# Kernel optimization log

Hardware: AMD Instinct MI355X
Metric: run time of the kernel (lower is better)

## Reference

```python
"""One inference step (DEPTH = 4 layers) of a hybrid streaming encoder trunk, run for two request groups
that share all parameters.

Layer i uses token mixer (i mod 3): 0 = forgetting attention (FoX), 1 = stick-breaking attention,
2 = gated linear attention (GLA). In every layer the mixer heads run in parallel with 4 memory
cross-attention heads: one RMSNorm, one combined input projection whose columns are split among the
mixer groups and the memory-query group, and one output projection over the concatenated head outputs.
A squared-ReLU MLP follows every layer. A final RMSNorm closes the trunk. No positional encoding anywhere.

Inputs:
  x_prompt (BATCH, SEQ, D_MODEL), x_sample (DEC_BATCH, DEC_SEQ, D_MODEL)
  cache_fox_k, cache_fox_v (N_FOX, DEC_BATCH, PAST_LEN, 12, 128); cache_fox_logf (N_FOX, DEC_BATCH, PAST_LEN, 12)
  cache_sb_k, cache_sb_v (N_SB, DEC_BATCH, PAST_LEN, 12, 128)
  state_gla (N_GLA, DEC_BATCH, 4, 192, 384)
  cache_mem_k, cache_mem_v (DEPTH, DEC_BATCH, 256, 4, 128)
  mem_prompt (BATCH, 256, D_MODEL), then the weights.

Returns the tuple
  (y_prompt (BATCH, SEQ, D_MODEL), y_sample (DEC_BATCH, DEC_SEQ, D_MODEL),
   fox_k_p, fox_v_p (N_FOX, BATCH, SEQ, 12, 128), fox_logf_p (N_FOX, BATCH, SEQ, 12),
   sb_k_p, sb_v_p (N_SB, BATCH, SEQ, 12, 128), gla_state_p (N_GLA, BATCH, 4, 192, 384),
   mem_k_p, mem_v_p (DEPTH, BATCH, 256, 4, 128),
   fox_k_s, fox_v_s (N_FOX, DEC_BATCH, DEC_SEQ, 12, 128), fox_logf_s (N_FOX, DEC_BATCH, DEC_SEQ, 12),
   sb_k_s, sb_v_s (N_SB, DEC_BATCH, DEC_SEQ, 12, 128), gla_state_s (N_GLA, DEC_BATCH, 4, 192, 384))
"""
import jax, jax.numpy as jnp
from jax import lax
import numpy as np

D_MODEL = 2048
BATCH = 1
SEQ = 8192
DEPTH = 4
DEC_BATCH = 8
DEC_SEQ = 64
PAST_LEN = 1024

CHUNK = 64
Q_BLOCK = 128
N_MIXERS = 3
HEAD_DIM = 128
ATTN_HEADS = 12
ATTN_W = ATTN_HEADS * HEAD_DIM
N_MEM = 256
MEM_HEADS = 4
MEM_W = MEM_HEADS * HEAD_DIM
GLA_HEADS = 4
GLA_DK = 192
GLA_DV = 384
GLA_KW = GLA_HEADS * GLA_DK
GLA_VW = GLA_HEADS * GLA_DV
GLA_RANK = 16
GLA_GATE_TEMP = 16.0
D_FF = 4 * D_MODEL
RMS_EPS = 1e-6
FOX_COLS = (ATTN_W, ATTN_W, ATTN_W, ATTN_HEADS, MEM_W)
SB_COLS = (ATTN_W, ATTN_W, ATTN_W, MEM_W)
GLA_COLS = (GLA_KW, GLA_KW, GLA_VW, GLA_VW, GLA_RANK, MEM_W)
N_FOX = len(range(0, DEPTH, N_MIXERS))
N_SB = len(range(1, DEPTH, N_MIXERS))
N_GLA = len(range(2, DEPTH, N_MIXERS))


def rmsnorm(x, g):
    xf = x.astype(jnp.float32)
    y = xf * lax.rsqrt(jnp.mean(jnp.square(xf), axis=-1, keepdims=True) + RMS_EPS)
    return (y * g.astype(jnp.float32)).astype(x.dtype)


def split_cols(z, sizes):
    return jnp.split(z, [int(c) for c in np.cumsum(sizes)[:-1]], axis=-1)


def heads(a, n, d):
    return a.reshape(a.shape[0], a.shape[1], n, d)


def query_blocks(a, nb):
    return jnp.swapaxes(a.reshape(a.shape[0], nb, Q_BLOCK, *a.shape[2:]), 0, 1)


def unblock(a):
    return jnp.swapaxes(a, 0, 1).reshape(a.shape[1], -1, *a.shape[3:])


def fox_attend(q, k, v, fq, fk, q_pos, k_pos):
    s = jnp.einsum('bqhd,bkhd->bhqk', q, k, preferred_element_type=jnp.float32) * (HEAD_DIM ** -0.5)
    bias = jnp.swapaxes(fq, 1, 2)[:, :, :, None] - jnp.swapaxes(fk, 1, 2)[:, :, None, :]
    s = jnp.where(k_pos[None, :] <= q_pos[:, None], s + bias, -jnp.inf)
    p = jax.nn.softmax(s, axis=-1)
    return jnp.einsum('bhqk,bkhd->bqhd', p.astype(v.dtype), v)


def sb_attend(q, k, v, q_pos, k_pos):
    z = jnp.einsum('bqhd,bkhd->bhqk', q, k, preferred_element_type=jnp.float32) * (HEAD_DIM ** -0.5)
    mask = k_pos[None, :] < q_pos[:, None]
    sp = jnp.where(mask, jax.nn.softplus(z), 0.0)
    after = lax.cumsum(sp, axis=3, reverse=True) - sp
    a = jnp.where(mask, jnp.exp(jax.nn.log_sigmoid(z) - after), 0.0)
    return jnp.einsum('bhqk,bkhd->bqhd', a.astype(v.dtype), v)


def fox_mixer(h, w_in, b_f, past):
    B, T, _ = h.shape
    q, k, v, f_logit, q_mem = split_cols(h @ w_in, FOX_COLS)
    q, k, v = (heads(a, ATTN_HEADS, HEAD_DIM) for a in (q, k, v))
    logf = jax.nn.log_sigmoid((f_logit + b_f).astype(jnp.float32))
    if past is None:
        F = jnp.cumsum(logf, axis=1)
        pos = jnp.arange(T)
        nb = T // Q_BLOCK

        def block(args):
            qb, fb, pb = args
            return fox_attend(qb, k, v, fb, F, pb, pos)

        o = unblock(lax.map(block, (query_blocks(q, nb), query_blocks(F, nb), pos.reshape(nb, Q_BLOCK))))
    else:
        pk, pv, plogf = past
        P = pk.shape[1]
        F = jnp.cumsum(jnp.concatenate([plogf.astype(jnp.float32), logf], axis=1), axis=1)
        o = fox_attend(q, jnp.concatenate([pk, k], axis=1), jnp.concatenate([pv, v], axis=1),
                       F[:, P:], F, P + jnp.arange(T), jnp.arange(P + T))
    return o.reshape(B, T, ATTN_W), q_mem, (k, v, logf.astype(h.dtype))


def sb_mixer(h, w_in, past):
    B, T, _ = h.shape
    q, k, v, q_mem = split_cols(h @ w_in, SB_COLS)
    q, k, v = (heads(a, ATTN_HEADS, HEAD_DIM) for a in (q, k, v))
    if past is None:
        pos = jnp.arange(T)
        nb = T // Q_BLOCK

        def block(args):
            qb, pb = args
            return sb_attend(qb, k, v, pb, pos)

        o = unblock(lax.map(block, (query_blocks(q, nb), pos.reshape(nb, Q_BLOCK))))
    else:
        pk, pv = past
        P = pk.shape[1]
        o = sb_attend(q, jnp.concatenate([pk, k], axis=1), jnp.concatenate([pv, v], axis=1),
                      P + jnp.arange(T), jnp.arange(P + T))
    return o.reshape(B, T, ATTN_W), q_mem, (k, v)


def gla_recurrence(q, k, v, log_a, S0):
    B, T, H, dk = q.shape
    C = min(CHUNK, T)
    n = T // C
    causal = jnp.tril(jnp.ones((C, C), dtype=bool))[None, :, :, None, None]

    def chunks(a):
        return jnp.swapaxes(a.astype(jnp.float32).reshape(B, n, C, *a.shape[2:]), 0, 1)

    def step(S, xs):
        qc, kc, vc, gc = xs
        G = jnp.cumsum(gc, axis=1)
        o_inter = jnp.einsum('bthk,bhkv->bthv', qc * jnp.exp(G), S)
        decay = jnp.exp(jnp.where(causal, G[:, :, None] - G[:, None, :], -jnp.inf))
        A = jnp.einsum('bthk,bshk,btshk->bhts', qc, kc, decay)
        o_intra = jnp.einsum('bhts,bshv->bthv', A, vc)
        G_last = G[:, -1]
        S_new = jnp.exp(G_last)[..., None] * S + jnp.einsum(
            'bshk,bshv->bhkv', kc * jnp.exp(G_last[:, None] - G), vc)
        return S_new, o_inter + o_intra

    S, o = lax.scan(step, S0.astype(jnp.float32), (chunks(q), chunks(k), chunks(v), chunks(log_a)))
    return unblock(o), S.astype(S0.dtype)


def gla_mixer(h, w_in, w_gate2, b_gate, b_r, norm_g, S0):
    B, T, _ = h.shape
    q, k, v, r, g_low, q_mem = split_cols(h @ w_in, GLA_COLS)
    log_a = jax.nn.log_sigmoid((g_low @ w_gate2 + b_gate).astype(jnp.float32)) / GLA_GATE_TEMP
    o, S = gla_recurrence(heads(q, GLA_HEADS, GLA_DK) * (GLA_DK ** -0.5), heads(k, GLA_HEADS, GLA_DK),
                          heads(v, GLA_HEADS, GLA_DV), heads(log_a, GLA_HEADS, GLA_DK), S0)
    o = rmsnorm(o.astype(h.dtype), norm_g).reshape(B, T, GLA_VW) * jax.nn.silu(r + b_r)
    return o, q_mem, S


def memory_kv(mem, g, w_kv):
    B, M, _ = mem.shape
    mk, mv = jnp.split(rmsnorm(mem, g) @ w_kv, 2, axis=-1)
    return mk.reshape(B, M, MEM_HEADS, HEAD_DIM), mv.reshape(B, M, MEM_HEADS, HEAD_DIM)


def memory_attend(q_mem, mk, mv):
    B, T, _ = q_mem.shape
    q = heads(q_mem, MEM_HEADS, HEAD_DIM)
    s = jnp.einsum('bqhd,bmhd->bhqm', q, mk, preferred_element_type=jnp.float32) * (HEAD_DIM ** -0.5)
    p = jax.nn.softmax(s, axis=-1)
    return jnp.einsum('bhqm,bmhd->bqhd', p.astype(mv.dtype), mv).reshape(B, T, MEM_W)


def squared_relu_mlp(h, w_up, w_down):
    return jnp.square(jax.nn.relu(h @ w_up)) @ w_down


def setup_inputs(seed: int = 0) -> dict:
    key = jax.random.key(seed)
    ks = jax.random.split(key, 32)
    D = D_MODEL

    def nrm(i, shape, scale):
        return jax.random.normal(ks[i], shape, jnp.float32) * scale

    return {
        'x_prompt': nrm(0, (BATCH, SEQ, D), 1.0),
        'x_sample': nrm(1, (DEC_BATCH, DEC_SEQ, D), 1.0),
        'cache_fox_k': nrm(2, (N_FOX, DEC_BATCH, PAST_LEN, ATTN_HEADS, HEAD_DIM), 1.0),
        'cache_fox_v': nrm(3, (N_FOX, DEC_BATCH, PAST_LEN, ATTN_HEADS, HEAD_DIM), 1.0),
        'cache_fox_logf': jax.nn.log_sigmoid(2.0 + nrm(4, (N_FOX, DEC_BATCH, PAST_LEN, ATTN_HEADS), 1.0)),
        'cache_sb_k': nrm(5, (N_SB, DEC_BATCH, PAST_LEN, ATTN_HEADS, HEAD_DIM), 1.0),
        'cache_sb_v': nrm(6, (N_SB, DEC_BATCH, PAST_LEN, ATTN_HEADS, HEAD_DIM), 1.0),
        'state_gla': nrm(7, (N_GLA, DEC_BATCH, GLA_HEADS, GLA_DK, GLA_DV), 0.5),
        'cache_mem_k': nrm(8, (DEPTH, DEC_BATCH, N_MEM, MEM_HEADS, HEAD_DIM), 1.0),
        'cache_mem_v': nrm(9, (DEPTH, DEC_BATCH, N_MEM, MEM_HEADS, HEAD_DIM), 1.0),
        'mem_prompt': nrm(10, (BATCH, N_MEM, D), 1.0),
        'norm_mix_g': 1.0 + nrm(11, (DEPTH, D), 0.02),
        'norm_mlp_g': 1.0 + nrm(12, (DEPTH, D), 0.02),
        'norm_mem_g': 1.0 + nrm(13, (DEPTH, D), 0.02),
        'norm_final_g': 1.0 + nrm(14, (D,), 0.02),
        'w_mem_kv': nrm(15, (DEPTH, D, 2 * MEM_W), D ** -0.5),
        'w_in_fox': nrm(16, (N_FOX, D, sum(FOX_COLS)), D ** -0.5),
        'b_forget': jax.random.uniform(ks[17], (N_FOX, ATTN_HEADS), jnp.float32, 0.0, 4.0),
        'w_out_fox': nrm(18, (N_FOX, ATTN_W + MEM_W, D), (ATTN_W + MEM_W) ** -0.5),
        'w_in_sb': nrm(19, (N_SB, D, sum(SB_COLS)), D ** -0.5),
        'w_out_sb': nrm(20, (N_SB, ATTN_W + MEM_W, D), (ATTN_W + MEM_W) ** -0.5),
        'w_in_gla': nrm(21, (N_GLA, D, sum(GLA_COLS)), D ** -0.5),
        'w_gate2_gla': nrm(22, (N_GLA, GLA_RANK, GLA_KW), GLA_RANK ** -0.5),
        'b_gate_gla': nrm(23, (N_GLA, GLA_KW), 0.1),
        'b_outgate_gla': nrm(24, (N_GLA, GLA_VW), 0.02),
        'norm_gla_g': 1.0 + nrm(25, (N_GLA, GLA_HEADS, GLA_DV), 0.02),
        'w_out_gla': nrm(26, (N_GLA, GLA_VW + MEM_W, D), (GLA_VW + MEM_W) ** -0.5),
        'w_up': nrm(27, (DEPTH, D, D_FF), D ** -0.5),
        'w_down': nrm(28, (DEPTH, D_FF, D), D_FF ** -0.5),
    }


def reference(x_prompt, x_sample, cache_fox_k, cache_fox_v, cache_fox_logf, cache_sb_k, cache_sb_v,
              state_gla, cache_mem_k, cache_mem_v, mem_prompt, norm_mix_g, norm_mlp_g, norm_mem_g,
              norm_final_g, w_mem_kv, w_in_fox, b_forget, w_out_fox, w_in_sb, w_out_sb, w_in_gla,
              w_gate2_gla, b_gate_gla, b_outgate_gla, norm_gla_g, w_out_gla, w_up, w_down):

    def trunk(x, sample):
        fox_st, sb_st, gla_st, mem_st = [], [], [], []
        for i in range(DEPTH):
            kind, j = i % N_MIXERS, i // N_MIXERS
            h = rmsnorm(x, norm_mix_g[i])
            if sample:
                mk, mv = cache_mem_k[i], cache_mem_v[i]
            else:
                mk, mv = memory_kv(mem_prompt, norm_mem_g[i], w_mem_kv[i])
                mem_st.append((mk, mv))
            if kind == 0:
                past = (cache_fox_k[j], cache_fox_v[j], cache_fox_logf[j]) if sample else None
                o, q_mem, st = fox_mixer(h, w_in_fox[j], b_forget[j], past)
                fox_st.append(st)
                w_out = w_out_fox[j]
            elif kind == 1:
                past = (cache_sb_k[j], cache_sb_v[j]) if sample else None
                o, q_mem, st = sb_mixer(h, w_in_sb[j], past)
                sb_st.append(st)
                w_out = w_out_sb[j]
            else:
                S0 = state_gla[j] if sample else jnp.zeros((x.shape[0], GLA_HEADS, GLA_DK, GLA_DV), x.dtype)
                o, q_mem, st = gla_mixer(h, w_in_gla[j], w_gate2_gla[j], b_gate_gla[j], b_outgate_gla[j],
                                         norm_gla_g[j], S0)
                gla_st.append(st)
                w_out = w_out_gla[j]
            x = x + jnp.concatenate([o, memory_attend(q_mem, mk, mv)], axis=-1) @ w_out
            x = x + squared_relu_mlp(rmsnorm(x, norm_mlp_g[i]), w_up[i], w_down[i])
        return rmsnorm(x, norm_final_g), fox_st, sb_st, gla_st, mem_st

    y_prompt, fox_p, sb_p, gla_p, mem_p = trunk(x_prompt, False)
    y_sample, fox_s, sb_s, gla_s, _ = trunk(x_sample, True)

    def stack(sts, n):
        return jnp.stack([st[n] for st in sts])

    return (y_prompt, y_sample,
            stack(fox_p, 0), stack(fox_p, 1), stack(fox_p, 2),
            stack(sb_p, 0), stack(sb_p, 1), jnp.stack(gla_p),
            stack(mem_p, 0), stack(mem_p, 1),
            stack(fox_s, 0), stack(fox_s, 1), stack(fox_s, 2),
            stack(sb_s, 0), stack(sb_s, 1), jnp.stack(gla_s))
```

## Files before the change

### kernel.hip

```cpp
#include <hip/hip_runtime.h>
#include <hip/hip_bf16.h>
#include <cstdio>
#include <cstdint>

#define MK_PER_PHASE 0
#ifndef MK_PER_PHASE
#define MK_PER_PHASE 0
#endif

constexpr int DM = 2048, TP = 8192, TS = 512, MT = TP + TS, NB = 8, CSEQ = 64, PAST = 1024, SKS = PAST + CSEQ;
constexpr int HD = 128, NH = 12, AW = NH * HD, MEMW = 512, NMEM = 256, MH = 4;
constexpr int GH = 4, GDK = 192, GDV = 384, GKW = GH * GDK, GVW = GH * GDV, GRANK = 16;
constexpr int DFF = 8192, ZLD = 5376, NLAYER = 4;
constexpr int NCHUNK = TP / 64 + NB;
constexpr float RMS_EPS = 1e-6f;

constexpr size_t O_YP = 0;
constexpr size_t O_YS = O_YP + (size_t)TP * DM;
constexpr size_t O_FKP = O_YS + (size_t)TS * DM;
constexpr size_t O_FVP = O_FKP + (size_t)2 * TP * AW;
constexpr size_t O_FLP = O_FVP + (size_t)2 * TP * AW;
constexpr size_t O_SKP = O_FLP + (size_t)2 * TP * NH;
constexpr size_t O_SVP = O_SKP + (size_t)TP * AW;
constexpr size_t O_GSP = O_SVP + (size_t)TP * AW;
constexpr size_t O_MKP = O_GSP + (size_t)GH * GDK * GDV;
constexpr size_t O_MVP = O_MKP + (size_t)NLAYER * NMEM * MEMW;
constexpr size_t O_FKS = O_MVP + (size_t)NLAYER * NMEM * MEMW;
constexpr size_t O_FVS = O_FKS + (size_t)2 * TS * AW;
constexpr size_t O_FLS = O_FVS + (size_t)2 * TS * AW;
constexpr size_t O_SKS = O_FLS + (size_t)2 * TS * NH;
constexpr size_t O_SVS = O_SKS + (size_t)TS * AW;
constexpr size_t O_GSS = O_SVS + (size_t)TS * AW;
constexpr size_t O_END = O_GSS + (size_t)NB * GH * GDK * GDV;

constexpr size_t al256(size_t x) { return (x + 255) & ~(size_t)255; }
constexpr size_t WS_CTL = 0, CTL_BYTES = 2u << 20;
constexpr size_t WS_WIN = CTL_BYTES;
constexpr size_t WS_WOUT = WS_WIN + (size_t)NLAYER * ZLD * DM * 2;
constexpr size_t WS_WUP = WS_WOUT + (size_t)NLAYER * DM * DM * 2;
constexpr size_t WS_WDN = WS_WUP + (size_t)NLAYER * DFF * DM * 2;
constexpr size_t WS_WMKV = WS_WDN + (size_t)NLAYER * DM * DFF * 2;
constexpr size_t WS_X = WS_WMKV + (size_t)NLAYER * 1024 * DM * 2;
constexpr size_t WS_XB = WS_X + (size_t)MT * DM * 4;
constexpr size_t WS_Z = WS_XB + (size_t)MT * DM * 2;
constexpr size_t WS_OC = WS_Z + (size_t)MT * ZLD * 2;
constexpr size_t WS_U = WS_OC + (size_t)MT * DM * 2;
constexpr size_t WS_GU = WS_U + (size_t)MT * DFF * 2;
constexpr size_t WS_GDEC = WS_GU + (size_t)NCHUNK * GH * GDV * GDK * 4;
constexpr size_t WS_KVF = al256(WS_GDEC + (size_t)NCHUNK * GH * GDK * 4);
constexpr size_t KVS_ONE = (size_t)NB * SKS * AW * 2;
constexpr size_t WS_KVS = WS_KVF + 4 * KVS_ONE;
constexpr size_t WS_MEMC = WS_KVS + 2 * KVS_ONE;
constexpr size_t MEMC_ONE = (size_t)NB * NMEM * MEMW * 2;
constexpr size_t WS_MEMH = WS_MEMC + 8 * MEMC_ONE;
constexpr size_t WS_MKVB = WS_MEMH + (size_t)NLAYER * NMEM * DM * 2;
constexpr size_t WS_RSS = WS_MKVB + (size_t)NLAYER * NMEM * 1024 * 2;
constexpr size_t WS_END = WS_RSS + (size_t)2 * MT * 32 * 4;

constexpr int CW_BAR = 4096;
constexpr int CW_QUEUE = 8192;
constexpr int CW_KQ = 12288;
constexpr int CW_QQ = 16384;

constexpr int LDS_WORK = 136 * 1024;
constexpr int MISC_OFF = LDS_WORK;
constexpr int LDS_BYTES = 147456;

#define GAS __attribute__((address_space(1)))
#define LAS __attribute__((address_space(3)))
typedef unsigned short bf16_t;
typedef unsigned u32x4 __attribute__((ext_vector_type(4)));
typedef unsigned u32x2 __attribute__((ext_vector_type(2)));
typedef float f32x4 __attribute__((ext_vector_type(4)));
typedef float f32x2 __attribute__((ext_vector_type(2)));
typedef float f32x16 __attribute__((ext_vector_type(16)));
typedef short bf16x8 __attribute__((ext_vector_type(8)));
typedef short s16x4 __attribute__((ext_vector_type(4)));
#define LDS_WAIT() asm volatile("s_waitcnt lgkmcnt(0)" ::: "memory")
#define VM_WAIT() asm volatile("s_waitcnt vmcnt(0)" ::: "memory")
#define SBAR() __builtin_amdgcn_sched_barrier(0)
__device__ __forceinline__ unsigned cvtpk(float lo, float hi) { unsigned r; asm volatile("v_cvt_pk_bf16_f32 %0, %1, %2" : "=v"(r) : "v"(lo), "v"(hi)); return r; }
__device__ __forceinline__ float bf2f(unsigned short b) { return __uint_as_float((unsigned)b << 16); }
__device__ __forceinline__ u32x4 pack8u(f32x4 a, f32x4 b) { u32x4 w = {cvtpk(a[0], a[1]), cvtpk(a[2], a[3]), cvtpk(b[0], b[1]), cvtpk(b[2], b[3])}; return w; }
__device__ __forceinline__ bf16x8 pack8(f32x4 a, f32x4 b) { u32x4 w = pack8u(a, b); return *reinterpret_cast<bf16x8*>(&w); }
__device__ __forceinline__ float wave_sum(float v) {
#pragma unroll
    for (int o = 1; o < 64; o <<= 1) v += __shfl_xor(v, o);
    return v;
}
__device__ __forceinline__ float log_sigmoidf(float x) { return fminf(x, 0.f) - log1pf(expf(-fabsf(x))); }
__device__ __forceinline__ int opaque_tid_w(int wave) { int l; asm volatile("v_mbcnt_lo_u32_b32 %0, -1, 0\n\tv_mbcnt_hi_u32_b32 %0, -1, %0" : "=v"(l)); return wave * 64 + l; }
#define opaque_tid() opaque_tid_w(g_wave)
template <class T> __device__ __forceinline__ T* launder_s(T* p) { asm volatile("" : "+s"(p)); return p; }
#define XB_TMO      128
#define XB_XCNT(j)  (256  + 64 * (j))
#define XB_XSUB(j)  (1280 + 64 * (j))
#define XB_XGEN(j)  (2304 + 64 * (j))
#define XB_TOP      3328
#define XB_TOPGEN   3392
#define XCD_BAR_WORDS 3456
#define XB_SPIN_CAP (1u << 18)
__device__ __forceinline__ unsigned xb_ld(unsigned* p)              { return __hip_atomic_load(p, __ATOMIC_RELAXED, __HIP_MEMORY_SCOPE_AGENT); }
__device__ __forceinline__ unsigned xb_add(unsigned* p, unsigned v) { return __hip_atomic_fetch_add(p, v, __ATOMIC_RELAXED, __HIP_MEMORY_SCOPE_AGENT); }
__device__ __forceinline__ unsigned xb_xcc_id() { return (unsigned)__builtin_amdgcn_s_getreg((3 << 11) | 20) & 0xFu; }
#define XB_SPIN(cond, bar) do { unsigned _sp = 0; while (cond) { __builtin_amdgcn_s_sleep(1); \
    if ((++_sp & 255u) == 0u) { if (xb_ld(&(bar)[XB_TMO])) break; if (_sp > XB_SPIN_CAP) { atomicAdd(&(bar)[XB_TMO], 1u); break; } } } } while (0)
struct XcdBarrier { unsigned* bar; unsigned x; volatile LAS unsigned* st; };
__device__ __forceinline__ XcdBarrier xcd_barrier_post(unsigned* bar, volatile LAS unsigned* st) {
    XcdBarrier b; b.bar = bar; b.x = xb_xcc_id(); b.st = st;
    if (threadIdx.x == 0) (void)xb_add(&bar[XB_XCNT(b.x)], 1u);
    return b;
}
__device__ __forceinline__ void xcd_barrier_complete(unsigned* bar, unsigned x, unsigned& nloc, unsigned& nx) {
    const unsigned G = gridDim.x * gridDim.y * gridDim.z;
    unsigned sum, cnt, mine, sp = 0u;
    for (;;) {
        sum = 0u; cnt = 0u; mine = 0u;
#pragma unroll
        for (unsigned j = 0; j < 16; ++j) { const unsigned c = xb_ld(&bar[XB_XCNT(j)]); sum += c; cnt += (c > 0u) ? 1u : 0u; mine = (j == x) ? c : mine; }
        if (sum == G) break;
        __builtin_amdgcn_s_sleep(1);
        if ((++sp & 255u) == 0u) { if (xb_ld(&bar[XB_TMO])) break; if (sp > XB_SPIN_CAP) { atomicAdd(&bar[XB_TMO], 1u); break; } }
    }
    nloc = mine > 0u ? mine : 1u; nx = cnt > 0u ? cnt : 1u;
}
__device__ __forceinline__ void xcd_barrier(const XcdBarrier& b) {
    asm volatile("s_waitcnt vmcnt(0)" ::: "memory");
    __syncthreads();
    if (threadIdx.x == 0) {
        unsigned* bar = b.bar;
        __builtin_amdgcn_s_waitcnt(0);
        unsigned nloc = b.st[0], nx = b.st[1];
        if (nloc == 0u) { xcd_barrier_complete(bar, b.x, nloc, nx); b.st[0] = nloc; b.st[1] = nx; }
        const unsigned old = xb_add(&bar[XB_XSUB(b.x)], 1u);
        const unsigned gen = old / nloc;
        if (old + 1u == (gen + 1u) * nloc) {
            __builtin_amdgcn_fence(__ATOMIC_RELEASE, "agent");
            asm volatile("s_waitcnt vmcnt(0)" ::: "memory");
            const unsigned og = xb_add(&bar[XB_TOP], 1u);
            const unsigned tg = og / nx;
            if (og + 1u == (tg + 1u) * nx) xb_add(&bar[XB_TOPGEN], 1u);
            else XB_SPIN(xb_ld(&bar[XB_TOPGEN]) == tg, bar);
            __builtin_amdgcn_fence(__ATOMIC_ACQUIRE, "agent");
            xb_add(&bar[XB_XGEN(b.x)], 1u);
            asm volatile("s_waitcnt vmcnt(0)" ::: "memory");
        } else {
            XB_SPIN(xb_ld(&bar[XB_XGEN(b.x)]) == gen, bar);
            __builtin_amdgcn_fence(__ATOMIC_ACQUIRE, "agent");
            asm volatile("s_waitcnt vmcnt(0)" ::: "memory");
        }
    }
    __syncthreads();
}

namespace pg8 {
constexpr int BM = 256, BK = 64, HALF = 128, HTB = HALF * BK * 2, STAGE_BYTES = 8 * HTB, NXCD = 8, WGM = 8;
__host__ __device__ __forceinline__ int lds_byte(int r, int c) { const int st = (r >> 4) * 2 + (c >> 5), rr = r & 15, cc = c & 31, ob = rr * 64 + cc * 2; return st * 1024 + (ob ^ (((ob >> 9) & 1) << 5)); }
__host__ __device__ __forceinline__ void stage_rc(int b, int& R, int& C) { const int st = b / 1024, sb = b % 1024, swz = sb ^ (((sb >> 9) & 1) << 5); R = (st >> 1) * 16 + swz / 64; C = (st & 1) * 32 + (swz % 64) / 2; }
__host__ __device__ __forceinline__ int perm32(int rho) { const int n = rho >> 4, i = rho & 15; return 8 * (i >> 2) + 4 * n + (i & 3); }

struct Unit { int pm, pn, g; const char* A; const char* B; };

struct Sched {
    int nM, nN, nwg, G, c, nextra;
    const char* A; const char* B; size_t tA, tB;
    const char* Ae; const char* Be; size_t tAe, tBe;
    __device__ __forceinline__ bool next(int i, Unit& u) const {
        const long L = (long)i * G + c; if (L >= nwg + nextra) return false;
        if (L >= nwg) { const int e = (int)(L - nwg); u.g = 1 + (e >> 2); u.pm = 0; u.pn = e & 3; u.A = Ae + (size_t)(e >> 2) * tAe; u.B = Be + (size_t)e * tBe; return true; }
        int wgid = (int)L; { const int q = nwg / NXCD, r = nwg % NXCD, xcd = wgid % NXCD, off = wgid / NXCD; wgid = (xcd < r ? xcd * (q + 1) : r * (q + 1) + (xcd - r) * q) + off; }
        const int nig = WGM * nN, gid = wgid / nig, fm = gid * WGM, gsz = (nM - fm) < WGM ? (nM - fm) : WGM;
        u.pm = fm + ((wgid % nig) % gsz); u.pn = (wgid % nig) / gsz; u.g = 0; u.A = A + (size_t)u.pm * tA; u.B = B + (size_t)u.pn * tB; return true;
    }
};

__device__ __forceinline__ void row_rstd8(const float* rss, int row0, int fq, float (&rs)[2][4]) {
    f32x4 a[2][4], b[2][4];
#pragma unroll
    for (int ai = 0; ai < 2; ++ai)
#pragma unroll
        for (int m = 0; m < 4; ++m) { const f32x4* p = (const f32x4*)(rss + (size_t)(row0 + ai * HALF + m * 16) * 32 + fq * 8); a[ai][m] = p[0]; b[ai][m] = p[1]; }
#pragma unroll
    for (int ai = 0; ai < 2; ++ai)
#pragma unroll
        for (int m = 0; m < 4; ++m) { const f32x4 v = a[ai][m] + b[ai][m]; float s = (v[0] + v[1]) + (v[2] + v[3]); s += __shfl_xor(s, 16); s += __shfl_xor(s, 32); rs[ai][m] = rsqrtf(s * (1.0f / DM) + RMS_EPS); }
}
struct EpiIn {
    static constexpr bool PERM = true, AFTER_DRAIN = false;
    bf16_t* z; const float* rss; float* out; bf16_t* kvb; bf16_t* mkvb; const float* bfg; unsigned* ctl; int kind, j;
    __device__ __forceinline__ void operator()(const f32x4 (&acc)[2][2][4][2], const Unit& u, int wr, int wc, int fr, int fq) const {
        const int row0 = u.pm * BM + wr * 64 + fr, colt = u.pn * BM, col0 = colt + wc * 32 + 8 * fq;
        if (u.g != 0) {
            const int e = u.g - 1; const bool isv = colt >= MEMW; float* of = out + (isv ? O_MVP : O_MKP) + (size_t)e * NMEM * MEMW; bf16_t* ob = mkvb + (size_t)e * NMEM * 1024;
#pragma unroll
            for (int ai = 0; ai < 2; ++ai)
#pragma unroll
                for (int m = 0; m < 4; ++m) { const int row = row0 + ai * HALF + m * 16;
#pragma unroll
                    for (int bj = 0; bj < 2; ++bj) { const int c = col0 + bj * HALF; const f32x4 v0 = acc[ai][bj][m][0], v1 = acc[ai][bj][m][1];
                        *(u32x4*)(ob + (size_t)row * 1024 + c) = pack8u(v0, v1);
                        float* o = of + (size_t)row * MEMW + (c - (isv ? MEMW : 0)); *(f32x4*)o = v0; *(f32x4*)(o + 4) = v1; } }
            return;
        }
        float rs[2][4]; row_rstd8(rss, row0, fq, rs);
        const bool kt = kind != 2 && colt >= AW && colt < 2 * AW, vt = kind != 2 && colt >= 2 * AW && colt < 3 * AW, smp = u.pm >= TP / BM;
        const int cbase = kt ? AW : 2 * AW;
        const size_t ocache = kind == 0 ? (smp ? (kt ? O_FKS : O_FVS) + (size_t)j * TS * AW : (kt ? O_FKP : O_FVP) + (size_t)j * TP * AW) : (smp ? (kt ? O_SKS : O_SVS) : (kt ? O_SKP : O_SVP));
        float* oc = out + ocache; bf16_t* kvs = kvb + (kt ? 0 : KVS_ONE / 2);
        const bool lft = kind == 0 && colt == 5120 && wc == 0 && fq < 2;
        float* lfo = out + (smp ? O_FLS + (size_t)j * TS * NH : O_FLP + (size_t)j * TP * NH);
        const bool nrm = kind == 0 && !smp && colt < 2 * AW;
        float nmx[2] = {0.f, 0.f};
#pragma unroll
        for (int ai = 0; ai < 2; ++ai)
#pragma unroll
            for (int m = 0; m < 4; ++m) { const int row = row0 + ai * HALF + m * 16, rr = smp ? row - TP : row; const float sc = rs[ai][m];
#pragma unroll
                for (int bj = 0; bj < 2; ++bj) { const int c = col0 + bj * HALF; const f32x4 v0 = acc[ai][bj][m][0] * sc, v1 = acc[ai][bj][m][1] * sc; const u32x4 w = pack8u(v0, v1);
                    *(u32x4*)(z + (size_t)row * ZLD + c) = w;
                    if (nrm) { float q = (v0[0] * v0[0] + v0[1] * v0[1]) + (v0[2] * v0[2] + v0[3] * v0[3]) + (v1[0] * v1[0] + v1[1] * v1[1]) + (v1[2] * v1[2] + v1[3] * v1[3]);
                        q += __shfl_xor(q, 16); q += __shfl_xor(q, 32); nmx[bj] = fmaxf(nmx[bj], q); }
                    if (kt || vt) { const int cc = c - cbase; float* o = oc + (size_t)rr * AW + cc; *(f32x4*)o = v0; *(f32x4*)(o + 4) = v1;
                        if (smp) *(u32x4*)(kvs + ((size_t)(rr >> 6) * SKS + PAST + (rr & 63)) * AW + cc) = w; }
                    if (lft && bj == 0) {
                        float* o = lfo + (size_t)rr * NH;
#pragma unroll
                        for (int e = 0; e < 8; ++e) { const int h = 8 * fq + e; if (h < NH) o[h] = log_sigmoidf((e < 4 ? v0[e & 3] : v1[e & 3]) + bfg[h]); } } } }
        if (nrm) {
#pragma unroll
            for (int bj = 0; bj < 2; ++bj) { float q = nmx[bj]; q = fmaxf(q, __shfl_xor(q, 1)); q = fmaxf(q, __shfl_xor(q, 2)); q = fmaxf(q, __shfl_xor(q, 4)); q = fmaxf(q, __shfl_xor(q, 8));
                if (fr == 0 && fq == 0) { const bool isq = colt < AW; const int h = (colt - (isq ? 0 : AW)) / HD + bj;
                    unsigned* t = isq ? ctl + CW_QQ + ((j * 32 + u.pm) * NH + h) * 4 + wc : ctl + CW_KQ + j * 64 + h * 4 + wc;
                    __hip_atomic_fetch_max(t, __float_as_uint(q), __ATOMIC_RELAXED, __HIP_MEMORY_SCOPE_AGENT); } }
        }
    }
};
struct EpiRes {
    static constexpr bool PERM = true, AFTER_DRAIN = false;
    float* x; bf16_t* xb; float* rss;
    __device__ __forceinline__ void operator()(const f32x4 (&acc)[2][2][4][2], const Unit& u, int wr, int wc, int fr, int fq) const {
        const int row0 = u.pm * BM + wr * 64 + fr, col0 = u.pn * BM + wc * 32 + 8 * fq;
#pragma unroll
        for (int ai = 0; ai < 2; ++ai)
#pragma unroll
            for (int m = 0; m < 4; ++m) { const int row = row0 + ai * HALF + m * 16; float ss = 0.f;
#pragma unroll
                for (int bj = 0; bj < 2; ++bj) { float* p = x + (size_t)row * DM + col0 + bj * HALF;
                    const f32x4 a = *(const f32x4*)p + acc[ai][bj][m][0], b = *(const f32x4*)(p + 4) + acc[ai][bj][m][1];
                    *(f32x4*)p = a; *(f32x4*)(p + 4) = b; *(u32x4*)(xb + (size_t)row * DM + col0 + bj * HALF) = pack8u(a, b);
                    ss += (a[0] * a[0] + a[1] * a[1]) + (a[2] * a[2] + a[3] * a[3]) + (b[0] * b[0] + b[1] * b[1]) + (b[2] * b[2] + b[3] * b[3]); }
                ss += __shfl_xor(ss, 16); ss += __shfl_xor(ss, 32);
                if (fq == 0) rss[(size_t)row * 32 + u.pn * 4 + wc] = ss;
                if (m & 1) asm volatile("" ::: "memory"); }
    }
};
struct EpiUp {
    static constexpr bool PERM = true, AFTER_DRAIN = false;
    bf16_t* o; const float* rss;
    __device__ __forceinline__ void operator()(const f32x4 (&acc)[2][2][4][2], const Unit& u, int wr, int wc, int fr, int fq) const {
        const int row0 = u.pm * BM + wr * 64 + fr, col0 = u.pn * BM + wc * 32 + 8 * fq;
        float rs[2][4]; row_rstd8(rss, row0, fq, rs);
#pragma unroll
        for (int ai = 0; ai < 2; ++ai)
#pragma unroll
            for (int m = 0; m < 4; ++m) { const int row = row0 + ai * HALF + m * 16; const float sc = rs[ai][m];
#pragma unroll
                for (int bj = 0; bj < 2; ++bj) { f32x4 v0 = acc[ai][bj][m][0] * sc, v1 = acc[ai][bj][m][1] * sc;
#pragma unroll
                    for (int e = 0; e < 4; ++e) { const float a = fmaxf(v0[e], 0.f), b = fmaxf(v1[e], 0.f); v0[e] = a * a; v1[e] = b * b; }
                    *(u32x4*)(o + (size_t)row * DFF + col0 + bj * HALF) = pack8u(v0, v1); } }
    }
};

struct SchedSplit {
    int S, nu, G, c; const char* A; const char* B; size_t tA, tB, kbytes;
    __device__ __forceinline__ bool next(int i, Unit& u) const {
        const int e = i * G + c; if (e >= nu) return false;
        const int tile = e / S, sp = e - tile * S; u.pm = TP / BM + (tile >> 3); u.pn = tile & 7; u.g = sp;
        u.A = A + (size_t)u.pm * tA + (size_t)sp * kbytes; u.B = B + (size_t)u.pn * tB + (size_t)sp * kbytes; return true;
    }
};
struct EpiPart {
    static constexpr bool PERM = true, AFTER_DRAIN = false;
    float* part;
    __device__ __forceinline__ void operator()(const f32x4 (&acc)[2][2][4][2], const Unit& u, int wr, int wc, int fr, int fq) const {
        const int row0 = (u.pm - TP / BM) * BM + wr * 64 + fr, col0 = u.pn * BM + wc * 32 + 8 * fq; float* base = part + (size_t)u.g * TS * DM;
#pragma unroll
        for (int ai = 0; ai < 2; ++ai)
#pragma unroll
            for (int m = 0; m < 4; ++m) { const int row = row0 + ai * HALF + m * 16;
#pragma unroll
                for (int bj = 0; bj < 2; ++bj) { float* p = base + (size_t)row * DM + col0 + bj * HALF; *(f32x4*)p = acc[ai][bj][m][0]; *(f32x4*)(p + 4) = acc[ai][bj][m][1]; } }
    }
};

template <class Epi, class Sch>
__device__ __forceinline__ void gemm_phase(LAS unsigned char* lds, const int K, const int lda, const int ldb, const Sch& S, const Epi& E, const int tid) {
    const int wid = __builtin_amdgcn_readfirstlane(tid >> 6), lane = tid & 63, wr = wid >> 2, wc = wid & 3, fr = lane & 15, fq = lane >> 4;
    const int nt = K / BK;
    unsigned voffA[2], voffB[2];
#pragma unroll
    for (int i = 0; i < 2; ++i) { int R, C; stage_rc(tid * 16 + i * 8192, R, C); const int Rb = Epi::PERM ? ((R & ~31) + perm32(R & 31)) : R;
        voffA[i] = (unsigned)(R * lda + C) * 2u; voffB[i] = (unsigned)(Rb * ldb + C) * 2u; }
    const size_t kstep = (size_t)(BK * 2);
    const size_t hstepA = (size_t)HALF * lda * 2, hstepB = (size_t)HALF * ldb * 2;
    const unsigned ldsw = (unsigned)wid * 1024u;
    const int aoff = lds_byte(wr * 64 + fr, fq * 8), boff = lds_byte(wc * 32 + fr, fq * 8);
#define PG8_SA(b, h) (((b) * 2 + (h)) * HTB)
#define PG8_SB(b, h) ((4 + (b) * 2 + (h)) * HTB)
#define PG8_STAGE(bufoff, gbase, voff) do { _Pragma("unroll") for (int _i = 0; _i < 2; ++_i) \
        __builtin_amdgcn_global_load_lds((const unsigned*)((const char*)(gbase) + (voff)[_i]), (LAS unsigned*)(lds + (bufoff) + ldsw + _i * 8192), 16, 0, 0); } while (0)
#define PG8_LDA(dst, b, h) do { _Pragma("unroll") for (int m = 0; m < 4; ++m) _Pragma("unroll") for (int k = 0; k < 2; ++k) dst[m][k] = *(const LAS bf16x8*)(lds + PG8_SA(b, h) + aoff + m * 2048 + k * 1024); } while (0)
#define PG8_LDB(dst, b, h) do { _Pragma("unroll") for (int n = 0; n < 2; ++n) _Pragma("unroll") for (int k = 0; k < 2; ++k) dst[n][k] = *(const LAS bf16x8*)(lds + PG8_SB(b, h) + boff + n * 2048 + k * 1024); } while (0)
#define PG8_MMA(ai, bj, At, Bt) do { __builtin_amdgcn_s_setprio(1); _Pragma("unroll") for (int m = 0; m < 4; ++m) _Pragma("unroll") for (int n = 0; n < 2; ++n) _Pragma("unroll") for (int k = 0; k < 2; ++k) \
        acc[ai][bj][m][n] = __builtin_amdgcn_mfma_f32_16x16x32_bf16(Bt[n][k], At[m][k], acc[ai][bj][m][n], 0, 0, 0); __builtin_amdgcn_s_setprio(0); } while (0)
#define PG8_WAIT_V(n) asm volatile("s_waitcnt vmcnt(" #n ")" ::: "memory")
#define PG8_WAIT_L(n) asm volatile("s_waitcnt lgkmcnt(" #n ")" ::: "memory")
#define PG8_BAR __builtin_amdgcn_s_barrier()
#define PG8_SCHED __builtin_amdgcn_sched_barrier(0)
    Unit cur, nxt; int ui = 0;
    if (!S.next(0, cur)) return;
    f32x4 acc[2][2][4][2];
#pragma unroll
    for (int a = 0; a < 2; ++a)
#pragma unroll
        for (int b = 0; b < 2; ++b)
#pragma unroll
            for (int m = 0; m < 4; ++m)
#pragma unroll
                for (int n = 0; n < 2; ++n) acc[a][b][m][n] = (f32x4){0.f, 0.f, 0.f, 0.f};
    bf16x8 At[4][2], B0[2][2], B1[2][2];
    const char* cA = cur.A; const char* cB = cur.B;
    PG8_STAGE(PG8_SB(0, 0), cB, voffB); PG8_STAGE(PG8_SB(0, 1), cB + hstepB, voffB); PG8_STAGE(PG8_SA(0, 0), cA, voffA); PG8_STAGE(PG8_SA(0, 1), cA + hstepA, voffA);
    if (wr == 1) PG8_BAR;
    PG8_WAIT_V(2); PG8_BAR;
    PG8_STAGE(PG8_SB(1, 0), cB + kstep, voffB); PG8_STAGE(PG8_SA(1, 0), cA + kstep, voffA); PG8_STAGE(PG8_SB(1, 1), cB + hstepB + kstep, voffB);
    PG8_WAIT_V(6); PG8_BAR;
    for (;;) {
        const bool has_next = S.next(ui + 1, nxt);
        const char* nA = has_next ? nxt.A : cA; const char* nB = has_next ? nxt.B : cB;
        for (int t = 0; t < nt; t += 2) {
            const bool last = (t == nt - 2);
            const char* a1 = cA + (size_t)(t + 1) * kstep;
            const char* a2 = last ? nA : cA + (size_t)(t + 2) * kstep; const char* b2 = last ? nB : cB + (size_t)(t + 2) * kstep;
            const char* a3 = a2 + kstep; const char* b3 = b2 + kstep;
            PG8_LDB(B0, 0, 0); PG8_LDB(B1, 0, 1); PG8_SCHED; PG8_LDA(At, 0, 0); PG8_STAGE(PG8_SA(1, 1), a1 + hstepA, voffA);
            PG8_WAIT_V(8); PG8_WAIT_L(0); PG8_BAR; PG8_MMA(0, 0, At, B0); PG8_MMA(0, 1, At, B1); PG8_BAR; PG8_SCHED;
            PG8_LDA(At, 0, 1); PG8_STAGE(PG8_SB(0, 0), b2, voffB); PG8_STAGE(PG8_SB(0, 1), b2 + hstepB, voffB); PG8_STAGE(PG8_SA(0, 0), a2, voffA);
            PG8_WAIT_V(8); PG8_WAIT_L(0); PG8_BAR; PG8_MMA(1, 0, At, B0); PG8_MMA(1, 1, At, B1); PG8_BAR; PG8_SCHED;
            PG8_LDB(B0, 1, 0); PG8_LDB(B1, 1, 1); PG8_SCHED; PG8_LDA(At, 1, 0); PG8_STAGE(PG8_SA(0, 1), a2 + hstepA, voffA);
            PG8_WAIT_V(8); PG8_WAIT_L(0); PG8_BAR; PG8_MMA(0, 0, At, B0); PG8_MMA(0, 1, At, B1); PG8_BAR; PG8_SCHED;
            PG8_LDA(At, 1, 1); PG8_STAGE(PG8_SB(1, 0), b3, voffB); PG8_STAGE(PG8_SB(1, 1), b3 + hstepB, voffB); PG8_STAGE(PG8_SA(1, 0), a3, voffA);
            PG8_WAIT_V(8); PG8_WAIT_L(0); PG8_BAR; PG8_MMA(1, 0, At, B0); PG8_MMA(1, 1, At, B1); PG8_BAR; PG8_SCHED;
        }
        if (wr == 0) PG8_BAR;
        E(acc, cur, wr, wc, fr, fq);
        if (!has_next) break;
#pragma unroll
        for (int a = 0; a < 2; ++a)
#pragma unroll
            for (int b = 0; b < 2; ++b)
#pragma unroll
                for (int m = 0; m < 4; ++m)
#pragma unroll
                    for (int n = 0; n < 2; ++n) acc[a][b][m][n] = (f32x4){0.f, 0.f, 0.f, 0.f};
        cur = nxt; cA = nA; cB = nB; ++ui;
        if (wr == 1) PG8_BAR;
    }
    PG8_WAIT_V(0);
    PG8_BAR;
#undef PG8_SA
#undef PG8_SB
#undef PG8_STAGE
#undef PG8_LDA
#undef PG8_LDB
#undef PG8_MMA
#undef PG8_WAIT_V
#undef PG8_WAIT_L
#undef PG8_BAR
#undef PG8_SCHED
}
}

namespace att {
constexpr float SCALE = 0.08838834764831845f;
constexpr float THR = 8.f;
constexpr int NW = 8, QBLK = 32, KVBLK = 64, QB = NW * QBLK, D = 128;
constexpr int SHM_V = KVBLK * D * 2, SHM_K = KVBLK * D * 2;
constexpr int ATT_LDS = 2 * SHM_V + 2 * SHM_K + NW * 64 * 4;
constexpr int BOS_OFF = ATT_LDS;
constexpr int BOS_BYTES = 8192 * 4;
constexpr int SCR_OFF = BOS_OFF + 2 * BOS_BYTES;
constexpr int WINF = 1 << 30;
static_assert(SCR_OFF + 256 <= LDS_WORK, "attention LDS map");

#define KSWZ(row, colB) ((row) * 256 + ((colB) ^ (((row) & 7) << 4)))
__device__ __forceinline__ int v_st(int k, int c) { const int kk = (k & ~0xC) | ((k & 4) << 1) | ((k & 8) >> 1); return ((kk >> 3) * 4 + (c >> 5)) * 512 + ((kk & 7) * 32 + (c & 31)) * 2; }
__device__ __forceinline__ int v_rd_base(int lane) { return ((lane & 3) << 3) | (((lane >> 2) & 3) << 6) | (((lane >> 4) & 1) << 5) | (((lane >> 5) & 1) << 8); }
constexpr int v_rd_off(int d0, int ks, int half) { return d0 * 512 + ks * 4096 + half * 2048; }
__device__ __forceinline__ int crow(int r, int hi) { return (r & 3) + 8 * (r >> 2) + 4 * hi; }
__device__ __forceinline__ bf16x8 load8(const bf16_t* p) { return *reinterpret_cast<const bf16x8*>(p); }

__device__ __forceinline__ void mask_tile(f32x16& p0, f32x16& p1, int dq, unsigned W) {
    const float NEG = -__builtin_inff();
#pragma unroll
    for (int r = 0; r < 16; ++r) {
        const int c = (r & 3) + 8 * (r >> 2);
        if ((unsigned)(dq - c) >= W) p0[r] = NEG;
        if ((unsigned)(dq - c - 32) >= W) p1[r] = NEG;
    }
}
__device__ __forceinline__ void partialSM(f32x16& p0, f32x16& p1, float& m_reg, float& mn, float& alpha) {
    float pmax = p0[0]; for (int r = 1; r < 16; ++r) pmax = fmaxf(pmax, p0[r]); for (int r = 0; r < 16; ++r) pmax = fmaxf(pmax, p1[r]);
    { auto rr = __builtin_amdgcn_permlane32_swap(__float_as_uint(pmax), __float_as_uint(pmax), false, false);
      pmax = fmaxf(__uint_as_float(rr[0]), __uint_as_float(rr[1])); }
    constexpr float C2 = 1.4426950408889634f * SCALE;
    if (__builtin_expect(__all((pmax - m_reg) * SCALE <= THR), 1)) { mn = m_reg; alpha = 1.f; }
    else { mn = fmaxf(m_reg, pmax); alpha = __builtin_amdgcn_exp2f((m_reg - mn) * C2); m_reg = mn; }
    const float mnL = -mn * C2;
    for (int r = 0; r < 16; ++r) p0[r] = fmaf(p0[r], C2, mnL); for (int r = 0; r < 16; ++r) p1[r] = fmaf(p1[r], C2, mnL);
    for (int r = 0; r < 16; ++r) p0[r] = __builtin_amdgcn_exp2f(p0[r]);
}
#define PK4(P, B_, OUT) do { unsigned a0 = cvtpk(P[B_+0], P[B_+1]), a1 = cvtpk(P[B_+2], P[B_+3]);                          \
        unsigned b0 = cvtpk(P[B_+4], P[B_+5]), b1 = cvtpk(P[B_+6], P[B_+7]);                                             \
        auto r0 = __builtin_amdgcn_permlane32_swap(a0, b0, false, false); auto r1 = __builtin_amdgcn_permlane32_swap(a1, b1, false, false); \
        u32x4 w = {r0[0], r1[0], r0[1], r1[1]}; OUT = *reinterpret_cast<bf16x8*>(&w); } while (0)
__device__ __forceinline__ void finishSM(f32x16& p0, f32x16& p1, float alpha, float& l_reg, bf16x8& pa0, bf16x8& pa1, bf16x8& pa2, bf16x8& pa3) {
    for (int r = 0; r < 16; ++r) p1[r] = __builtin_amdgcn_exp2f(p1[r]);
    float ps = 0; for (int r = 0; r < 16; ++r) ps += p0[r]; for (int r = 0; r < 16; ++r) ps += p1[r];
    { auto rr = __builtin_amdgcn_permlane32_swap(__float_as_uint(ps), __float_as_uint(ps), false, false);
      ps = __uint_as_float(rr[0]) + __uint_as_float(rr[1]); }
    l_reg = l_reg * alpha + ps;
    PK4(p0, 0, pa0); PK4(p0, 8, pa1); PK4(p1, 0, pa2); PK4(p1, 8, pa3);
}
template <int KB, bool BIAS>
__device__ __forceinline__ void qkt(f32x16& p0, f32x16& p1, const char* K_lds, int r32, int hi, const bf16x8* qr, const float* bk) {
    if constexpr (BIAS) {
#pragma unroll
        for (int i = 0; i < 4; ++i) { const f32x4 a = *(const f32x4*)(bk + 8 * i), b = *(const f32x4*)(bk + 32 + 8 * i);
            p0[4 * i] = a[0]; p0[4 * i + 1] = a[1]; p0[4 * i + 2] = a[2]; p0[4 * i + 3] = a[3];
            p1[4 * i] = b[0]; p1[4 * i + 1] = b[1]; p1[4 * i + 2] = b[2]; p1[4 * i + 3] = b[3]; }
    } else { p0 = f32x16{}; p1 = f32x16{}; }
    const char* kb[4];
#pragma unroll
    for (int dd = 0; dd < 4; ++dd) kb[dd] = K_lds + KB * SHM_K + KSWZ(r32, (dd * 16 + hi * 8) * 2);
#pragma unroll
    for (int d0 = 0; d0 < 8; ++d0) { const char* a = kb[d0 & 3] + (d0 >> 2) * 128;
        bf16x8 b0 = *reinterpret_cast<const bf16x8*>(a);
        bf16x8 b1 = *reinterpret_cast<const bf16x8*>(a + 32 * 256);
        p0 = __builtin_amdgcn_mfma_f32_32x32x16_bf16(b0, qr[d0], p0, 0, 0, 0);
        p1 = __builtin_amdgcn_mfma_f32_32x32x16_bf16(b1, qr[d0], p1, 0, 0, 0); }
}
template <int VB>
__device__ __forceinline__ void pv_tile(f32x16* o, int vb0, bf16x8 pa0, bf16x8 pa1, bf16x8 pa2, bf16x8 pa3) {
#define TRRD(dst, off) asm volatile("ds_read_b64_tr_b16 %0, %1 offset:%2" : "=&v"(dst) : "v"(vb0), "i"(off) : "memory")
#define PV_D0(d0) do { s16x4 l0, l1, l2, l3, h0, h1, h2, h3; constexpr int b_ = VB * SHM_V + v_rd_off(d0, 0, 0); \
        TRRD(l0, b_); TRRD(h0, b_ + 2048); TRRD(l1, b_ + 4096); TRRD(h1, b_ + 6144); TRRD(l2, b_ + 8192); TRRD(h2, b_ + 10240); TRRD(l3, b_ + 12288); TRRD(h3, b_ + 14336); \
        asm volatile("s_waitcnt lgkmcnt(0)" ::: "memory"); SBAR();   \
        o[d0] = __builtin_amdgcn_mfma_f32_32x32x16_bf16(pa0, (bf16x8){l0[0], l0[1], l0[2], l0[3], h0[0], h0[1], h0[2], h0[3]}, o[d0], 0, 0, 0);   \
        o[d0] = __builtin_amdgcn_mfma_f32_32x32x16_bf16(pa1, (bf16x8){l1[0], l1[1], l1[2], l1[3], h1[0], h1[1], h1[2], h1[3]}, o[d0], 0, 0, 0);   \
        o[d0] = __builtin_amdgcn_mfma_f32_32x32x16_bf16(pa2, (bf16x8){l2[0], l2[1], l2[2], l2[3], h2[0], h2[1], h2[2], h2[3]}, o[d0], 0, 0, 0);   \
        o[d0] = __builtin_amdgcn_mfma_f32_32x32x16_bf16(pa3, (bf16x8){l3[0], l3[1], l3[2], l3[3], h3[0], h3[1], h3[2], h3[3]}, o[d0], 0, 0, 0); } while (0)
    PV_D0(0); PV_D0(1); PV_D0(2); PV_D0(3);
#undef PV_D0
#undef TRRD
}

struct Blk { const bf16_t* Q; const bf16_t* K; const bf16_t* V; bf16_t* O; int ldq, ldkv, ldo; int P0, skv, nrows; int bmode; const float* lf0; int n0; const float* lf1;
             const unsigned* qq; const unsigned* kq; int jlo, bsel; };
struct Seam { bf16x8 qr[8]; bf16x8 st_v0, st_v1, st_k0, st_k1; };
__device__ __forceinline__ int blk_jhi(const Blk& b) { int j = (b.P0 + QB - 1) / KVBLK + 1; const int m = b.skv / KVBLK; return j > m ? m : j; }

__device__ __forceinline__ void prepare_bias(Blk& b, char* lds, int g_wave) {
    const int tid = opaque_tid();
    float* bos = (float*)(lds + BOS_OFF + b.bsel * BOS_BYTES); float* scr = (float*)(lds + SCR_OFF);
    const int nk = blk_jhi(b) * KVBLK, lane = tid & 63, wid = tid >> 6;
    b.jlo = 0;
    if (b.bmode == 0) { for (int k = tid; k < nk; k += 512) bos[k] = 0.f; __syncthreads(); return; }
    float v[16]; float tot = 0.f; const int k0 = tid * 16; const bool in = k0 < nk;
#pragma unroll
    for (int i = 0; i < 16; ++i) { const int k = k0 + i; v[i] = in ? (k < b.n0 ? b.lf0[(size_t)k * NH] : b.lf1[(size_t)(k - b.n0) * NH]) : 0.f; tot += v[i]; }
    float inc = tot;
#pragma unroll
    for (int o = 1; o < 64; o <<= 1) { const float y = __shfl_down(inc, o); if (lane + o < 64) inc += y; }
    if (lane == 0) scr[wid] = inc;
    if (tid == 0) ((int*)scr)[9] = 0;
    __syncthreads();
    float hiw = 0.f;
#pragma unroll
    for (int w = 0; w < 8; ++w) if (w > wid) hiw += scr[w];
    float run = (inc - tot) + hiw;
#pragma unroll
    for (int i = 15; i >= 0; --i) { const float lf = v[i]; v[i] = run; run += lf; }
    if (in) {
#pragma unroll
        for (int i = 0; i < 16; ++i) bos[k0 + i] = v[i] * (1.0f / SCALE);
    }
    if (b.qq != nullptr) {
        if (in && k0 == b.P0) scr[8] = v[0];
        __syncthreads();
        const float q2 = (__uint_as_float(b.qq[0]) + __uint_as_float(b.qq[1])) + (__uint_as_float(b.qq[2]) + __uint_as_float(b.qq[3]));
        const float k2 = (__uint_as_float(b.kq[0]) + __uint_as_float(b.kq[1])) + (__uint_as_float(b.kq[2]) + __uint_as_float(b.kq[3]));
        const float B = sqrtf(q2 * k2) * SCALE * 1.02f, cut = scr[8] - (2.f * B + 34.f);
        int cnt = 0;
#pragma unroll
        for (int i = 0; i < 16; ++i) cnt += (in && k0 + i < b.P0 && v[i] < cut) ? 1 : 0;
#pragma unroll
        for (int o = 1; o < 64; o <<= 1) cnt += __shfl_xor(cnt, o);
        if (lane == 0 && cnt) atomicAdd((int*)scr + 9, cnt);
        __syncthreads();
        b.jlo = ((int*)scr)[9] / KVBLK;
    }
    __syncthreads();
}

#define ROWK(p, ld, k0, rr) ((p) + (size_t)((k0) + (rr)) * (ld) + sc)
#define VMW() asm volatile("s_waitcnt vmcnt(0)" ::: "memory")
#define VMWN(n) asm volatile("s_waitcnt vmcnt(%0)" :: "i"(n) : "memory")
#define SLOAD_H(Kp, Vp, ld, k0) do { S.st_v0 = load8(ROWK(Vp, ld, k0, sr)); S.st_v1 = load8(ROWK(Vp, ld, k0, 32 + sr));              \
                         S.st_k0 = load8(ROWK(Kp, ld, k0, sr)); S.st_k1 = load8(ROWK(Kp, ld, k0, 32 + sr)); } while (0)
#define SWRITE_HK(bf) do { *(bf16x8*)(K_lds + (bf) * SHM_K + kws) = S.st_k0; *(bf16x8*)(K_lds + (bf) * SHM_K + kws + 32 * 256) = S.st_k1; } while (0)
#define SWRITE_HV(bf) do { *(bf16x8*)(V_lds + (bf) * SHM_V + vst0) = S.st_v0; *(bf16x8*)(V_lds + (bf) * SHM_V + vst1) = S.st_v1; } while (0)
#define SWRITE_H(bf) do { SWRITE_HV(bf); SWRITE_HK(bf); } while (0)
#define QROWP(b_) ((b_).Q + (size_t)((wid * QBLK + r32) & ((b_).nrows - 1)) * (b_).ldq + hi * 8)
__device__ __forceinline__ void att_prime(const Blk& cur, char* lds, Seam& S, int g_wave) {
    const int tid = opaque_tid();
    const int wid = __builtin_amdgcn_readfirstlane(tid >> 6), lane = tid & 63, r32 = lane & 31, hi = lane >> 5;
    const int sr = tid >> 4, sc = (tid & 15) * 8, kws = KSWZ(sr, sc * 2); char* K_lds = lds + 2 * SHM_V;
    const bf16_t* qp = QROWP(cur);
#pragma unroll
    for (int d0 = 0; d0 < 8; ++d0) S.qr[d0] = load8(qp + d0 * 16);
    SLOAD_H(cur.K, cur.V, cur.ldkv, cur.jlo * KVBLK); VMW(); SWRITE_HK(0);
    __syncthreads();
}
__device__ __forceinline__ void att_block(const Blk& cur, const Blk& nxt, char* lds, Seam& S, int g_wave) {
    const int tid = opaque_tid();
    const int wid = __builtin_amdgcn_readfirstlane(tid >> 6), lane = tid & 63, r32 = lane & 31, hi = lane >> 5;
    constexpr int W = WINF;
    const int j_lo = cur.jlo, NT = blk_jhi(cur) - j_lo;
    const int qlo = cur.P0 + wid * QBLK, qm = qlo + r32 - 4 * hi;
    char* V_lds = lds; char* K_lds = lds + 2 * SHM_V;
    float* ws = (float*)(lds + 2 * SHM_V + 2 * SHM_K) + wid * 64; float* li_l = ws, * al_l = ws + 32;
    const float* bos = (const float*)(lds + BOS_OFF + cur.bsel * BOS_BYTES) + 4 * hi;
    float m_reg = -1e30f, l_reg = 0; f32x16 o[4] = {};
    const int sr = tid >> 4, sc = (tid & 15) * 8, vst0 = v_st(sr, sc), vst1 = v_st(32 + sr, sc), kws = KSWZ(sr, sc * 2);
    const int vb0 = (int)(uintptr_t)V_lds + v_rd_base(lane);
    const bf16_t* Kh = cur.K; const bf16_t* Vh = cur.V; const int ldkv = cur.ldkv;
#define RESC(a) do { if (__any((a) < 1.f)) { if (hi == 0) al_l[r32] = (a); asm volatile("s_waitcnt lgkmcnt(0)" ::: "memory");              \
                     for (int d_ = 0; d_ < 4; ++d_) for (int r = 0; r < 16; ++r) o[d_][r] *= al_l[crow(r, hi)]; } } while (0)
#define KBASE(t) ((j_lo + (t)) * KVBLK)
#define MASKT(P0_, P1_, t) do { const int kb_ = KBASE(t); if (kb_ + KVBLK - 1 > qlo) mask_tile(P0_, P1_, qm - kb_, (unsigned)W); } while (0)
    constexpr int NQL = 8;
#define SEAM_K0() do { VMWN(NQL); SWRITE_HK(0); SBAR(); } while (0)
    f32x16 pA0, pA1, pB0, pB1; float mnA, mnB, alA, alB; bf16x8 pa0, pa1, pa2, pa3;
    SWRITE_HV(0); SBAR();
    if (NT > 1) SLOAD_H(Kh, Vh, ldkv, KBASE(1));
    SBAR(); qkt<0, true>(pA0, pA1, K_lds, r32, hi, S.qr, bos + KBASE(0));
    MASKT(pA0, pA1, 0); partialSM(pA0, pA1, m_reg, mnA, alA);
    if (NT > 1) { VMW(); SWRITE_H(1); }
    __syncthreads();
#define HALF_STEP(PX0, PX1, mnX, alX, PY0, PY1, alY, t, KB, VB, SB) do {                                                      \
        SBAR(); qkt<KB, true>(PX0, PX1, K_lds, r32, hi, S.qr, bos + KBASE(t));                                                \
        finishSM(PY0, PY1, alY, l_reg, pa0, pa1, pa2, pa3); SBAR();                                                           \
        if ((t) + 1 < NT) { SLOAD_H(Kh, Vh, ldkv, KBASE((t) + 1)); SBAR(); }                                                  \
        pv_tile<VB>(o, vb0, pa0, pa1, pa2, pa3); MASKT(PX0, PX1, (t)); partialSM(PX0, PX1, m_reg, mnX, alX);                  \
        __syncthreads();                                                                                                      \
        if ((t) + 1 < NT) { VMW(); SWRITE_H(SB); }                                                                            \
        RESC(alX); __syncthreads(); } while (0)
    for (int t = 1; t + 1 < NT; t += 2) {
        HALF_STEP(pB0, pB1, mnB, alB, pA0, pA1, alA, t, 1, 0, 0);
        HALF_STEP(pA0, pA1, mnA, alA, pB0, pB1, alB, t + 1, 0, 1, 1);
    }
    const bool even = (NT & 1) == 0;
    if (even) { SBAR(); qkt<1, true>(pB0, pB1, K_lds, r32, hi, S.qr, bos + KBASE(NT - 1)); SBAR(); }
    SLOAD_H(nxt.K, nxt.V, nxt.ldkv, nxt.jlo * KVBLK); SBAR();
    { const bf16_t* qp = QROWP(nxt);
#pragma unroll
      for (int d0 = 0; d0 < 8; ++d0) S.qr[d0] = load8(qp + d0 * 16); }
    SBAR();
    finishSM(pA0, pA1, alA, l_reg, pa0, pa1, pa2, pa3); SBAR();
    pv_tile<0>(o, vb0, pa0, pa1, pa2, pa3);
    if (even) { MASKT(pB0, pB1, NT - 1); partialSM(pB0, pB1, m_reg, mnB, alB); __syncthreads(); RESC(alB);
        finishSM(pB0, pB1, alB, l_reg, pa0, pa1, pa2, pa3); SBAR(); pv_tile<1>(o, vb0, pa0, pa1, pa2, pa3); }
    SBAR(); SEAM_K0();
    if (hi == 0) li_l[r32] = l_reg; asm volatile("s_waitcnt lgkmcnt(0)" ::: "memory");
    float rli[16];
#pragma unroll
    for (int r = 0; r < 16; ++r) rli[r] = __builtin_amdgcn_rcpf(li_l[crow(r, hi)]);
    if (wid * QBLK < cur.nrows) {
        bf16_t* Ow = cur.O + (size_t)(wid * QBLK) * cur.ldo;
#pragma unroll
        for (int r = 0; r < 16; ++r) { const int orow = crow(r, hi);
#pragma unroll
            for (int d0 = 0; d0 < 4; ++d0) { const float v = o[d0][r] * rli[r]; const float vn = __shfl_xor(v, 1);
                if ((r32 & 1) == 0) *(unsigned*)(Ow + (size_t)orow * cur.ldo + d0 * 32 + r32) = cvtpk(v, vn); } }
    }
    __syncthreads();
#undef RESC
#undef MASKT
#undef SEAM_K0
#undef HALF_STEP
}

__device__ __forceinline__ void sb_block(const Blk& b, char* lds, int g_wave) {
    const int tid = opaque_tid();
    const int wid = __builtin_amdgcn_readfirstlane(tid >> 6), lane = tid & 63, r32 = lane & 31, hi = lane >> 5;
    char* V_lds = lds; char* K_lds = lds + 2 * SHM_V; int* flags = (int*)(lds + 2 * SHM_V + 2 * SHM_K);
    const int sr = tid >> 4, sc = (tid & 15) * 8, vst0 = v_st(sr, sc), vst1 = v_st(32 + sr, sc), kws = KSWZ(sr, sc * 2);
    const int vb0 = (int)(uintptr_t)V_lds + v_rd_base(lane);
    bf16x8 qr[8];
    { const bf16_t* qp = QROWP(b);
#pragma unroll
      for (int d0 = 0; d0 < 8; ++d0) qr[d0] = load8(qp + d0 * 16); }
    const int NT = blk_jhi(b), qlo = b.P0 + wid * QBLK, pos = qlo + r32;
    bool wdead = wid * QBLK >= b.nrows;
    float prun = 1.f; f32x16 o[4] = {};
    constexpr float C2 = 1.4426950408889634f * SCALE;
    for (int t = NT - 1; t >= 0; --t) {
        const int kb = t * KVBLK;
        const bf16x8 k0 = load8(ROWK(b.K, b.ldkv, kb, sr)), k1 = load8(ROWK(b.K, b.ldkv, kb, 32 + sr)), v0 = load8(ROWK(b.V, b.ldkv, kb, sr)), v1 = load8(ROWK(b.V, b.ldkv, kb, 32 + sr));
        __syncthreads();
        *(bf16x8*)(K_lds + kws) = k0; *(bf16x8*)(K_lds + kws + 32 * 256) = k1; *(bf16x8*)(V_lds + vst0) = v0; *(bf16x8*)(V_lds + vst1) = v1;
        __syncthreads();
        if (!wdead && kb < qlo + QBLK - 1) {
            f32x16 p0, p1; qkt<0, false>(p0, p1, K_lds, r32, hi, qr, nullptr);
            if (kb + KVBLK - 1 >= qlo) {
                const float NEG = -__builtin_inff();
#pragma unroll
                for (int r = 0; r < 16; ++r) { const int key = kb + crow(r, hi); if (key >= pos) p0[r] = NEG; if (key + 32 >= pos) p1[r] = NEG; }
            }
#pragma unroll
            for (int r = 0; r < 16; ++r) {
                p0[r] = __builtin_amdgcn_rcpf(1.f + __builtin_amdgcn_exp2f(fminf(p0[r] * C2, 60.f))); p1[r] = __builtin_amdgcn_rcpf(1.f + __builtin_amdgcn_exp2f(fminf(p1[r] * C2, 60.f))); }
            float gl[8], gu[8];
#pragma unroll
            for (int g = 0; g < 8; ++g) { const float gp = g < 4 ? (p0[4 * g] * p0[4 * g + 1]) * (p0[4 * g + 2] * p0[4 * g + 3]) : (p1[4 * g - 16] * p1[4 * g - 15]) * (p1[4 * g - 14] * p1[4 * g - 13]);
                auto x = __builtin_amdgcn_permlane32_swap(__float_as_uint(gp), __float_as_uint(gp), false, false); gl[g] = __uint_as_float(x[0]); gu[g] = __uint_as_float(x[1]); }
            float s = 1.f, sown[8];
#pragma unroll
            for (int g = 7; g >= 0; --g) { const float su = s; s *= gu[g]; const float sl = s; s *= gl[g]; sown[g] = hi ? su : sl; }
#define SB_EL(P, q) do { const float rr_ = P[q]; P[q] = (1.f - rr_) * tt; tt *= rr_; } while (0)
#pragma unroll
            for (int g = 0; g < 8; ++g) { float tt = sown[g] * prun;
                if (g < 4) { const int q = 4 * g; SB_EL(p0, q + 3); SB_EL(p0, q + 2); SB_EL(p0, q + 1); SB_EL(p0, q); }
                else { const int q = 4 * g - 16; SB_EL(p1, q + 3); SB_EL(p1, q + 2); SB_EL(p1, q + 1); SB_EL(p1, q); } }
#undef SB_EL
            prun *= s;
            bf16x8 pa0, pa1, pa2, pa3;
            PK4(p0, 0, pa0); PK4(p0, 8, pa1); PK4(p1, 0, pa2); PK4(p1, 8, pa3);
            pv_tile<0>(o, vb0, pa0, pa1, pa2, pa3);
            wdead = __all(prun < 8.67e-19f);
        }
        if (lane == 0) flags[wid] = wdead ? 1 : 0;
        __syncthreads();
        const int alld = flags[0] & flags[1] & flags[2] & flags[3] & flags[4] & flags[5] & flags[6] & flags[7];
        if (alld) break;
    }
    if (wid * QBLK < b.nrows) {
        bf16_t* Ow = b.O + (size_t)(wid * QBLK) * b.ldo;
#pragma unroll
        for (int r = 0; r < 16; ++r) { const int orow = crow(r, hi);
#pragma unroll
            for (int d0 = 0; d0 < 4; ++d0) { const float v = o[d0][r]; const float vn = __shfl_xor(v, 1);
                if ((r32 & 1) == 0) *(unsigned*)(Ow + (size_t)orow * b.ldo + d0 * 32 + r32) = cvtpk(v, vn); } }
    }
    __syncthreads();
}
#undef ROWK
#undef VMW
#undef VMWN
#undef SLOAD_H
#undef SWRITE_HK
#undef SWRITE_HV
#undef SWRITE_H
#undef QROWP
#undef PK4
#undef KSWZ
#undef KBASE
}

namespace gla {
constexpr int ZQ = 0, ZK = GKW, ZV = 2 * GKW, ZR = 2 * GKW + GVW, ZG = 5120;
constexpr int KP = 72, QP = 200;
constexpr int L_G = 0;
constexpr int L_GLOW = 49152;
constexpr int L_TOT = 53248;
constexpr int L_QP = 54272;
constexpr int L_KPB = L_QP + 64 * QP * 2;
constexpr int L_AB = L_KPB + 64 * QP * 2;
constexpr int L_VT = L_AB + 64 * KP * 2;
constexpr int L_RS = L_VT + 128 * KP * 2;
constexpr int L_ST = 0;
constexpr int L1_KD = 54272;
constexpr int L1_VT = L1_KD + 192 * KP * 2;
static_assert(L_RS + 1024 <= LDS_WORK && L1_VT + 384 * KP * 2 <= LDS_WORK, "GLA LDS map");

__device__ __forceinline__ int chunk_row0(int c) { return c < TP / 64 ? c * 64 : TP + (c - TP / 64) * 64; }

__device__ __forceinline__ void decay_scan(const bf16_t* z, const float* wg2, const float* bg, int row0, int h, char* lds, int tid) {
    float* G = (float*)(lds + L_G); float* glow = (float*)(lds + L_GLOW); float* tot = (float*)(lds + L_TOT);
    for (int i = tid; i < 64 * 16; i += 512) glow[i] = bf2f(z[(size_t)(row0 + (i >> 4)) * ZLD + ZG + (i & 15)]);
    __syncthreads();
    if (tid < 384) {
        const int k = tid % 192, half = tid / 192; float w[16];
#pragma unroll
        for (int j = 0; j < 16; ++j) w[j] = wg2[(size_t)j * GKW + h * GDK + k];
        const float b = bg[h * GDK + k]; float g = 0.f;
        for (int s = half * 32; s < half * 32 + 32; ++s) { float a = b;
#pragma unroll
            for (int j = 0; j < 16; ++j) a += glow[s * 16 + j] * w[j];
            g += log_sigmoidf(a) * (1.0f / 16.0f); G[s * GDK + k] = g; }
        if (half == 0) tot[k] = g;
    }
    __syncthreads();
}

__device__ __forceinline__ void g1_unit(int c, int h, const bf16_t* z, const float* wg2, const float* bg, float* UT, float* DEC, char* lds, int g_wave) {
    const int tid = opaque_tid(); const int row0 = chunk_row0(c);
    decay_scan(z, wg2, bg, row0, h, lds, tid);
    const float* G = (const float*)(lds + L_G); const float* tot = (const float*)(lds + L_TOT);
    bf16_t* KD = (bf16_t*)(lds + L1_KD); bf16_t* VT = (bf16_t*)(lds + L1_VT);
    for (int it = tid; it < 192 * 8; it += 512) {
        const int k = it % 192, sb = it / 192; const float t0 = tot[k], glast = G[63 * GDK + k] + t0; float v[8];
#pragma unroll
        for (int i = 0; i < 8; ++i) { const int s = sb * 8 + i; const float g = G[s * GDK + k] + (s >= 32 ? t0 : 0.f);
            v[i] = bf2f(z[(size_t)(row0 + s) * ZLD + ZK + h * GDK + k]) * __expf(glast - g); }
        u32x4 w = {cvtpk(v[0], v[1]), cvtpk(v[2], v[3]), cvtpk(v[4], v[5]), cvtpk(v[6], v[7])};
        *(u32x4*)(KD + k * KP + sb * 8) = w;
        if (sb == 0) DEC[(size_t)(c * GH + h) * GDK + k] = __expf(glast);
    }
    for (int it = tid; it < 64 * 48; it += 512) {
        const int s = it & 63, vb = it >> 6; const u32x4 w = *(const u32x4*)(z + (size_t)(row0 + s) * ZLD + ZV + h * GDV + vb * 8);
#pragma unroll
        for (int i = 0; i < 4; ++i) { VT[(vb * 8 + 2 * i) * KP + s] = (bf16_t)(w[i] & 0xffffu); VT[(vb * 8 + 2 * i + 1) * KP + s] = (bf16_t)(w[i] >> 16); }
    }
    __syncthreads();
    const int wid = tid >> 6, lane = tid & 63, l32 = lane & 31, hi = lane >> 5, mq = wid & 3, nh = wid >> 2;
    f32x16 acc[3][3];
#pragma unroll
    for (int i = 0; i < 3; ++i)
#pragma unroll
        for (int j = 0; j < 3; ++j) acc[i][j] = f32x16{};
#pragma unroll
    for (int ks = 0; ks < 4; ++ks) { bf16x8 a[3], bb[3];
#pragma unroll
        for (int i = 0; i < 3; ++i) { a[i] = *(const bf16x8*)(VT + ((mq * 3 + i) * 32 + l32) * KP + ks * 16 + hi * 8); bb[i] = *(const bf16x8*)(KD + ((nh * 3 + i) * 32 + l32) * KP + ks * 16 + hi * 8); }
#pragma unroll
        for (int i = 0; i < 3; ++i)
#pragma unroll
            for (int j = 0; j < 3; ++j) acc[i][j] = __builtin_amdgcn_mfma_f32_32x32x16_bf16(a[i], bb[j], acc[i][j], 0, 0, 0); }
    float* out = UT + (size_t)(c * GH + h) * GDV * GDK;
#pragma unroll
    for (int i = 0; i < 3; ++i)
#pragma unroll
        for (int j = 0; j < 3; ++j)
#pragma unroll
            for (int r = 0; r < 16; ++r) out[(size_t)((mq * 3 + i) * 32 + att::crow(r, hi)) * GDK + (nh * 3 + j) * 32 + l32] = acc[i][j][r];
    __syncthreads();
}

__device__ __forceinline__ void g2_tile(int tile, float* UT, const float* DEC, const float* s0in, float* outp, float* outs, char* lds, int tid) {
    const int h = tile / 36, vt = (tile % 36) / 3, kt = tile % 3, vi = tid >> 4, kg = tid & 15, v = vt * 32 + vi, k = kt * 64 + kg * 4;
    float* T = (float*)lds;
    const size_t cstride = (size_t)GH * GDV * GDK; float* up = UT + ((size_t)h * GDV + v) * GDK + k; const float* dp = DEC + h * GDK + k;
    float zz = 0.f; asm volatile("" : "+v"(zz)); f32x4 S = {zz, zz, zz, zz};
    for (int c0 = 0; c0 < TP / 64; c0 += 8) { f32x4 u[8], d[8];
#pragma unroll
        for (int i = 0; i < 8; ++i) { u[i] = *(const f32x4*)(up + (size_t)(c0 + i) * cstride); d[i] = *(const f32x4*)(dp + (size_t)(c0 + i) * GH * GDK); }
#pragma unroll
        for (int i = 0; i < 8; ++i) { *(f32x4*)(up + (size_t)(c0 + i) * cstride) = S; S = d[i] * S + u[i]; } }
    const int kr = tid >> 3, v4 = (tid & 7) * 4;
    T[(kg * 4 + 0) * 33 + vi] = S[0]; T[(kg * 4 + 1) * 33 + vi] = S[1]; T[(kg * 4 + 2) * 33 + vi] = S[2]; T[(kg * 4 + 3) * 33 + vi] = S[3];
    __syncthreads();
    { f32x4 o = {T[kr * 33 + v4], T[kr * 33 + v4 + 1], T[kr * 33 + v4 + 2], T[kr * 33 + v4 + 3]}; *(f32x4*)(outp + ((size_t)h * GDK + kt * 64 + kr) * GDV + vt * 32 + v4) = o; }
    __syncthreads();
    for (int b = 0; b < NB; ++b) {
        const int c = TP / 64 + b; const size_t sb = ((size_t)b * GH + h) * GDK * GDV;
        { const f32x4 i4 = *(const f32x4*)(s0in + sb + (size_t)(kt * 64 + kr) * GDV + vt * 32 + v4); T[kr * 33 + v4] = i4[0]; T[kr * 33 + v4 + 1] = i4[1]; T[kr * 33 + v4 + 2] = i4[2]; T[kr * 33 + v4 + 3] = i4[3]; }
        __syncthreads();
        f32x4 s0 = {T[(kg * 4 + 0) * 33 + vi], T[(kg * 4 + 1) * 33 + vi], T[(kg * 4 + 2) * 33 + vi], T[(kg * 4 + 3) * 33 + vi]};
        const f32x4 u = *(const f32x4*)(up + (size_t)c * cstride), d = *(const f32x4*)(dp + (size_t)c * GH * GDK);
        *(f32x4*)(up + (size_t)c * cstride) = s0; const f32x4 sn = d * s0 + u;
        __syncthreads();
        T[(kg * 4 + 0) * 33 + vi] = sn[0]; T[(kg * 4 + 1) * 33 + vi] = sn[1]; T[(kg * 4 + 2) * 33 + vi] = sn[2]; T[(kg * 4 + 3) * 33 + vi] = sn[3];
        __syncthreads();
        { f32x4 o = {T[kr * 33 + v4], T[kr * 33 + v4 + 1], T[kr * 33 + v4 + 2], T[kr * 33 + v4 + 3]}; *(f32x4*)(outs + sb + (size_t)(kt * 64 + kr) * GDV + vt * 32 + v4) = o; }
        __syncthreads();
    }
}

__device__ __forceinline__ void g3_unit(int c, int h, const bf16_t* z, const float* wg2, const float* bg, const float* UT, const float* ng, const float* br, bf16_t* oc, char* lds, int g_wave) {
    const int tid = opaque_tid(); const int row0 = chunk_row0(c);
    decay_scan(z, wg2, bg, row0, h, lds, tid);
    const float* G = (const float*)(lds + L_G); const float* tot = (const float*)(lds + L_TOT);
    bf16_t* Qp = (bf16_t*)(lds + L_QP); bf16_t* Kp = (bf16_t*)(lds + L_KPB); bf16_t* Ab = (bf16_t*)(lds + L_AB); bf16_t* VT = (bf16_t*)(lds + L_VT); bf16_t* ST = (bf16_t*)(lds + L_ST);
    float* RS = (float*)(lds + L_RS);
    const float qs = 0.07216878364870322f;
    for (int it = tid; it < 64 * 24; it += 512) {
        const int s = it / 24, kb = (it % 24) * 8; float g[8];
#pragma unroll
        for (int i = 0; i < 8; ++i) g[i] = G[s * GDK + kb + i] + (s >= 32 ? tot[kb + i] : 0.f);
        const u32x4 qw = *(const u32x4*)(z + (size_t)(row0 + s) * ZLD + ZQ + h * GDK + kb), kw = *(const u32x4*)(z + (size_t)(row0 + s) * ZLD + ZK + h * GDK + kb);
        u32x4 qo, ko;
#pragma unroll
        for (int i = 0; i < 4; ++i) { const float e0 = __expf(g[2 * i]), e1 = __expf(g[2 * i + 1]);
            qo[i] = cvtpk(__uint_as_float(qw[i] << 16) * qs * e0, __uint_as_float(qw[i] & 0xffff0000u) * qs * e1);
            ko[i] = cvtpk(__uint_as_float(kw[i] << 16) * __builtin_amdgcn_rcpf(e0), __uint_as_float(kw[i] & 0xffff0000u) * __builtin_amdgcn_rcpf(e1)); }
        *(u32x4*)(Qp + s * QP + kb) = qo; *(u32x4*)(Kp + s * QP + kb) = ko;
    }
    __syncthreads();
    const int wid = tid >> 6, lane = tid & 63, l32 = lane & 31, hi = lane >> 5;
    if (wid < 4) {
        const int mt = wid & 1, nt = wid >> 1; f32x16 a = f32x16{};
        if (nt <= mt) {
#pragma unroll
            for (int ks = 0; ks < 12; ++ks) { const bf16x8 x = *(const bf16x8*)(Qp + (mt * 32 + l32) * QP + ks * 16 + hi * 8), y = *(const bf16x8*)(Kp + (nt * 32 + l32) * QP + ks * 16 + hi * 8);
                a = __builtin_amdgcn_mfma_f32_32x32x16_bf16(x, y, a, 0, 0, 0); }
        }
#pragma unroll
        for (int r = 0; r < 16; ++r) { const int t = mt * 32 + att::crow(r, hi), s = nt * 32 + l32; const float v = (s <= t) ? a[r] : 0.f; Ab[t * KP + s] = (bf16_t)(cvtpk(v, 0.f) & 0xffffu); }
    }
    __syncthreads();
    const int mt = wid & 1, nt = wid >> 1;
    f32x16 oacc[3];
    const float* Sb = UT + (size_t)(c * GH + h) * GDV * GDK;
#pragma unroll
    for (int vs = 0; vs < 3; ++vs) {
        for (int it = tid; it < 128 * 24; it += 512) { const int v = it / 24, kb = (it % 24) * 8; const float* p = Sb + (size_t)(vs * 128 + v) * GDK + kb;
            *(u32x4*)(ST + v * QP + kb) = pack8u(*(const f32x4*)p, *(const f32x4*)(p + 4)); }
        for (int it = tid; it < 64 * 16; it += 512) { const int s = it & 63, vb = it >> 6; const u32x4 w = *(const u32x4*)(z + (size_t)(row0 + s) * ZLD + ZV + h * GDV + vs * 128 + vb * 8);
#pragma unroll
            for (int i = 0; i < 4; ++i) { VT[(vb * 8 + 2 * i) * KP + s] = (bf16_t)(w[i] & 0xffffu); VT[(vb * 8 + 2 * i + 1) * KP + s] = (bf16_t)(w[i] >> 16); } }
        __syncthreads();
        f32x16 a = f32x16{};
#pragma unroll
        for (int ks = 0; ks < 12; ++ks) { const bf16x8 x = *(const bf16x8*)(Qp + (mt * 32 + l32) * QP + ks * 16 + hi * 8), y = *(const bf16x8*)(ST + (nt * 32 + l32) * QP + ks * 16 + hi * 8);
            a = __builtin_amdgcn_mfma_f32_32x32x16_bf16(x, y, a, 0, 0, 0); }
#pragma unroll
        for (int ks = 0; ks < 4; ++ks) { const bf16x8 x = *(const bf16x8*)(Ab + (mt * 32 + l32) * KP + ks * 16 + hi * 8), y = *(const bf16x8*)(VT + (nt * 32 + l32) * KP + ks * 16 + hi * 8);
            a = __builtin_amdgcn_mfma_f32_32x32x16_bf16(x, y, a, 0, 0, 0); }
        oacc[vs] = a;
        __syncthreads();
    }
#pragma unroll
    for (int r = 0; r < 16; ++r) { float q = oacc[0][r] * oacc[0][r] + oacc[1][r] * oacc[1][r] + oacc[2][r] * oacc[2][r];
        q += __shfl_xor(q, 1); q += __shfl_xor(q, 2); q += __shfl_xor(q, 4); q += __shfl_xor(q, 8); q += __shfl_xor(q, 16);
        if (l32 == 0) RS[(mt * 32 + att::crow(r, hi)) * 4 + nt] = q; }
    __syncthreads();
#pragma unroll
    for (int r = 0; r < 16; ++r) { const int t = mt * 32 + att::crow(r, hi); const f32x4 q4 = *(const f32x4*)(RS + t * 4);
        const float rstd = rsqrtf(((q4[0] + q4[1]) + (q4[2] + q4[3])) * (1.0f / GDV) + RMS_EPS);
#pragma unroll
        for (int vs = 0; vs < 3; ++vs) { const int cv = h * GDV + vs * 128 + nt * 32 + l32;
            const float gate = bf2f(z[(size_t)(row0 + t) * ZLD + ZR + cv]) + br[cv]; const float sg = gate / (1.f + __expf(-gate));
            const float val = oacc[vs][r] * rstd * ng[cv] * sg; const float vn = __shfl_xor(val, 1);
            if ((l32 & 1) == 0) *(unsigned*)(oc + (size_t)(row0 + t) * DM + cv) = cvtpk(val, vn); } }
    __syncthreads();
}
}

__device__ __forceinline__ int in_rowmap(int kind, int c) {
    if (kind == 0) return c < 4608 ? c : (c < 4620 ? 5120 + (c - 4608) : 4608 + (c - 4620));
    if (kind == 2) return c < 4608 ? c : (c < 4624 ? 5120 + (c - 4608) : 4608 + (c - 4624));
    return c;
}
__device__ __forceinline__ void tr_item(const float* W, int K, int N, bf16_t* WT, int kind, const float* gain, float* scr, int item, int lane) {
    const int nblk = (N + 31) >> 5, kb = item / nblk, nb = item - kb * nblk, k0 = 64 * kb, n0 = 32 * nb;
    const int nn = n0 + (lane & 31); const bool ok = nn < N;
    const float* src = W + (size_t)(k0 + (lane >> 5)) * N + (ok ? nn : 0);
    float v[32];
#pragma unroll
    for (int i = 0; i < 32; ++i) v[i] = src[(size_t)(2 * i) * N];
    if (gain) {
#pragma unroll
        for (int i = 0; i < 32; ++i) v[i] *= gain[k0 + 2 * i + (lane >> 5)];
    }
#pragma unroll
    for (int i = 0; i < 32; ++i) scr[(2 * i + (lane >> 5)) * 33 + (lane & 31)] = ok ? v[i] : 0.f;
    LDS_WAIT(); asm volatile("" ::: "memory");
    const int c = lane & 7;
#pragma unroll
    for (int j = 0; j < 4; ++j) { const int n = (lane >> 3) + 8 * j; const float* s = scr + (8 * c) * 33 + n;
        if (n0 + n < N) { u32x4 o; o[0] = cvtpk(s[0 * 33], s[1 * 33]); o[1] = cvtpk(s[2 * 33], s[3 * 33]); o[2] = cvtpk(s[4 * 33], s[5 * 33]); o[3] = cvtpk(s[6 * 33], s[7 * 33]);
            *(u32x4*)(WT + (size_t)in_rowmap(kind, n0 + n) * K + k0 + 8 * c) = o; } }
    LDS_WAIT(); asm volatile("" ::: "memory");
}
template <int NF4>
__device__ __forceinline__ void cvt_row2(const float* s0, bf16_t* d0, const float* s1, bf16_t* d1, int lane) {
    f32x4 a[NF4], b[NF4];
#pragma unroll
    for (int q = 0; q < NF4; ++q) { a[q] = *(const f32x4*)(s0 + q * 256 + lane * 4); b[q] = *(const f32x4*)(s1 + q * 256 + lane * 4); }
#pragma unroll
    for (int q = 0; q < NF4; ++q) { u32x2 w = {cvtpk(a[q][0], a[q][1]), cvtpk(a[q][2], a[q][3])}; *(u32x2*)(d0 + q * 256 + lane * 4) = w;
        u32x2 x = {cvtpk(b[q][0], b[q][1]), cvtpk(b[q][2], b[q][3])}; *(u32x2*)(d1 + q * 256 + lane * 4) = x; }
}

#ifndef EN_MASK
#define EN_MASK 0xFFFF
#endif
#define EN(k) ((EN_MASK >> (k)) & 1)
struct Args { const float* in[29]; float* out; unsigned char* ws; int ph_lo, ph_hi; };
constexpr int PPL = 9;
constexpr int PH_FINAL = 1 + PPL * NLAYER, PH_END = PH_FINAL + 1;
constexpr int PT_OFF = MISC_OFF + 256;
__device__ __forceinline__ unsigned long long ptab_raw(const char* lds, int k) {
    const unsigned long long v = ((const unsigned long long*)(lds + PT_OFF))[k];
    const unsigned l = __builtin_amdgcn_readfirstlane((unsigned)v), h = __builtin_amdgcn_readfirstlane((unsigned)(v >> 32));
    return ((unsigned long long)h << 32) | l;
}
#define PIN(k) ((const float*)(const GAS float*)ptab_raw(lds, (k)))
#define POUT() ((float*)(GAS float*)ptab_raw(lds, 29))
#define PWS() ((unsigned char*)(GAS unsigned char*)ptab_raw(lds, 30))

__global__ void __launch_bounds__(512, 2) trunk_fwd(Args args) {
    extern __shared__ __attribute__((aligned(16))) unsigned char lds_raw[];
    char* lds = (char*)lds_raw;
    volatile LAS unsigned* MISC = (volatile LAS unsigned*)((LAS unsigned char*)lds_raw + MISC_OFF);
    for (int u = threadIdx.x; u < 64; u += 512) MISC[u] = 0u;
    if (threadIdx.x < 29) ((unsigned long long*)(lds + PT_OFF))[threadIdx.x] = (unsigned long long)args.in[threadIdx.x];
    if (threadIdx.x == 29) ((unsigned long long*)(lds + PT_OFF))[29] = (unsigned long long)args.out;
    if (threadIdx.x == 30) ((unsigned long long*)(lds + PT_OFF))[30] = (unsigned long long)args.ws;
    const int g_wave = __builtin_amdgcn_readfirstlane(threadIdx.x >> 6);
    __syncthreads();
    const int G = gridDim.x, bx = blockIdx.x, vcu = (G % 8 == 0) ? (bx % 8) * (G / 8) + bx / 8 : bx;
#if !MK_PER_PHASE
    const XcdBarrier bar = xcd_barrier_post((unsigned*)(args.ws + WS_CTL) + CW_BAR, MISC + 8);
#define GRID_BAR() xcd_barrier(bar)
#else
#define GRID_BAR() do { } while (0)
#endif
    const int lo = args.ph_lo, hi = args.ph_hi;
#define IN(k) (lo <= (k) && (k) < hi)
#define SEAM(k) do { if ((k) + 1 < hi) GRID_BAR(); } while (0)
#define WSP(T, off) ((T*)(ws + (off)))

    if (EN(0) && IN(0)) {
        unsigned char* ws = PWS();
        const int tid = opaque_tid(), lane = tid & 63, wave = tid >> 6, gw = vcu * 8 + wave, NGW = G * 8;
        float* scr = (float*)(lds + wave * 16384);
        for (int L = 0; L < NLAYER; ++L) {
            const int kind = L % 3, j = L / 3;
            const float* win = kind == 0 ? PIN(16) + (size_t)j * DM * 5132 : (kind == 1 ? PIN(19) : PIN(21)); const int nin = kind == 0 ? 5132 : (kind == 1 ? 5120 : 5136);
            const float* wout = kind == 0 ? PIN(18) + (size_t)j * DM * DM : (kind == 1 ? PIN(20) : PIN(26));
            for (int it = gw; it < 32 * ((nin + 31) / 32); it += NGW) tr_item(win, DM, nin, WSP(bf16_t, WS_WIN) + (size_t)L * ZLD * DM, kind, PIN(11) + L * DM, scr, it, lane);
            for (int it = gw; it < 32 * 64; it += NGW) tr_item(wout, DM, DM, WSP(bf16_t, WS_WOUT) + (size_t)L * DM * DM, 1, nullptr, scr, it, lane);
            for (int it = gw; it < 32 * 256; it += NGW) tr_item(PIN(27) + (size_t)L * DM * DFF, DM, DFF, WSP(bf16_t, WS_WUP) + (size_t)L * DFF * DM, 1, PIN(12) + L * DM, scr, it, lane);
            for (int it = gw; it < 128 * 64; it += NGW) tr_item(PIN(28) + (size_t)L * DFF * DM, DFF, DM, WSP(bf16_t, WS_WDN) + (size_t)L * DM * DFF, 1, nullptr, scr, it, lane);
            for (int it = gw; it < 32 * 32; it += NGW) tr_item(PIN(15) + (size_t)L * DM * 1024, DM, 1024, WSP(bf16_t, WS_WMKV) + (size_t)L * 1024 * DM, 1, nullptr, scr, it, lane);
        }
        { const float* xp = PIN(0); const float* xs = PIN(1); float* X = WSP(float, WS_X); bf16_t* XB = WSP(bf16_t, WS_XB); float* RSA = WSP(float, WS_RSS);
        for (int m = gw; m < MT; m += NGW) {
            const float* src = m < TP ? xp + (size_t)m * DM : xs + (size_t)(m - TP) * DM; float ss = 0.f;
#pragma unroll
            for (int q = 0; q < 8; ++q) { const int o = q * 256 + lane * 4; const f32x4 v = *(const f32x4*)(src + o); *(f32x4*)(X + (size_t)m * DM + o) = v;
                u32x2 w = {cvtpk(v[0], v[1]), cvtpk(v[2], v[3])}; *(u32x2*)(XB + (size_t)m * DM + o) = w; ss += (v[0] * v[0] + v[1] * v[1]) + (v[2] * v[2] + v[3] * v[3]); }
            ss = wave_sum(ss);
            if (lane < 32) RSA[(size_t)m * 32 + lane] = lane == 0 ? ss : 0.f;
        } }
        { const float* mp = PIN(10); const float* gm = PIN(13); bf16_t* MEMH = WSP(bf16_t, WS_MEMH);
        for (int it = gw; it < NLAYER * NMEM; it += NGW) { const int i = it / NMEM, r = it % NMEM; const float* src = mp + (size_t)r * DM; const float* g = gm + (size_t)i * DM;
            f32x4 v[8]; float ss = 0.f;
#pragma unroll
            for (int q = 0; q < 8; ++q) { v[q] = *(const f32x4*)(src + q * 256 + lane * 4); ss += (v[q][0] * v[q][0] + v[q][1] * v[q][1]) + (v[q][2] * v[q][2] + v[q][3] * v[q][3]); }
            const float rstd = rsqrtf(wave_sum(ss) * (1.0f / DM) + RMS_EPS);
#pragma unroll
            for (int q = 0; q < 8; ++q) { const f32x4 gg = *(const f32x4*)(g + q * 256 + lane * 4); u32x2 w = {cvtpk(v[q][0] * rstd * gg[0], v[q][1] * rstd * gg[1]), cvtpk(v[q][2] * rstd * gg[2], v[q][3] * rstd * gg[3])};
                *(u32x2*)(MEMH + ((size_t)i * NMEM + r) * DM + q * 256 + lane * 4) = w; } } }
        { const float* ck = PIN(2); const float* cv = PIN(3); bf16_t* KVF = WSP(bf16_t, WS_KVF);
        for (int it = gw; it < 2 * NB * PAST; it += NGW) { const int jj = it / (NB * PAST), r = it % (NB * PAST); const size_t so = ((size_t)jj * NB * PAST + r) * AW, dof = ((size_t)(r / PAST) * SKS + (r % PAST)) * AW;
            cvt_row2<6>(ck + so, KVF + (size_t)(2 * jj) * (KVS_ONE / 2) + dof, cv + so, KVF + (size_t)(2 * jj + 1) * (KVS_ONE / 2) + dof, lane); } }
        { const float* ck = PIN(5); const float* cv = PIN(6); bf16_t* KVS = WSP(bf16_t, WS_KVS);
        for (int r = gw; r < NB * PAST; r += NGW) { const size_t so = (size_t)r * AW, dof = ((size_t)(r / PAST) * SKS + (r % PAST)) * AW;
            cvt_row2<6>(ck + so, KVS + dof, cv + so, KVS + KVS_ONE / 2 + dof, lane); } }
        { const float* ck = PIN(8); const float* cv = PIN(9); bf16_t* MEMC = WSP(bf16_t, WS_MEMC);
        for (int it = gw; it < NLAYER * NB * NMEM; it += NGW) { const int L = it / (NB * NMEM), r = it % (NB * NMEM); const size_t so = ((size_t)L * NB * NMEM + r) * MEMW, dof = (size_t)r * MEMW;
            cvt_row2<2>(ck + so, MEMC + (size_t)(2 * L) * (MEMC_ONE / 2) + dof, cv + so, MEMC + (size_t)(2 * L + 1) * (MEMC_ONE / 2) + dof, lane); } }
        SEAM(0);
    }

    for (int L = 0; L < NLAYER; ++L) {
        const int kind = L % 3, j = L / 3, base = 1 + PPL * L;
        if (EN(1) && IN(base + 0)) {
            unsigned char* ws = PWS();
            const int tid = opaque_tid();
            pg8::Sched S; S.nM = MT / 256; S.nN = kind == 1 ? 20 : 21; S.nwg = S.nM * S.nN; S.G = G; S.c = bx; S.nextra = L == 0 ? 16 : 0;
            S.A = (const char*)WSP(bf16_t, WS_XB); S.B = (const char*)(WSP(bf16_t, WS_WIN) + (size_t)L * ZLD * DM); S.tA = (size_t)256 * DM * 2; S.tB = (size_t)256 * DM * 2;
            S.Ae = (const char*)WSP(bf16_t, WS_MEMH); S.Be = (const char*)WSP(bf16_t, WS_WMKV); S.tAe = (size_t)NMEM * DM * 2; S.tBe = (size_t)256 * DM * 2;
            pg8::EpiIn E; E.z = WSP(bf16_t, WS_Z); E.rss = WSP(float, WS_RSS); E.out = POUT(); E.mkvb = WSP(bf16_t, WS_MKVB); E.kind = kind; E.j = j; E.ctl = (unsigned*)WSP(unsigned, WS_CTL);
            E.kvb = kind == 0 ? WSP(bf16_t, WS_KVF) + (size_t)(2 * j) * (KVS_ONE / 2) : WSP(bf16_t, WS_KVS); E.bfg = PIN(17) + j * NH;
            pg8::gemm_phase<pg8::EpiIn, pg8::Sched>((LAS unsigned char*)lds_raw, DM, DM, DM, S, E, tid);
            SEAM(base + 0);
        }
        if (IN(base + 1) && kind != 0) {
            unsigned char* ws = PWS();
            if (EN(2) && kind == 1) {
                bf16_t* Z = WSP(bf16_t, WS_Z); bf16_t* OC = WSP(bf16_t, WS_OC); bf16_t* KVS = WSP(bf16_t, WS_KVS);
                for (int n = vcu; n < 480; n += G) { att::Blk b; b.ldq = ZLD; b.ldo = DM; b.bmode = 0; b.lf0 = b.lf1 = nullptr; b.n0 = 0; b.qq = b.kq = nullptr; b.jlo = 0; b.bsel = 0;
                    if (n < 384) { const int h = n / 32, qb = n % 32; b.Q = Z + (size_t)qb * 256 * ZLD + h * HD; b.K = Z + AW + h * HD; b.V = Z + 2 * AW + h * HD; b.ldkv = ZLD;
                        b.O = OC + (size_t)qb * 256 * DM + h * HD; b.P0 = qb * 256; b.skv = TP; b.nrows = 256; }
                    else { const int m = n - 384, bb = m / NH, h = m % NH; b.Q = Z + (size_t)(TP + bb * 64) * ZLD + h * HD; b.K = KVS + (size_t)bb * SKS * AW + h * HD; b.V = KVS + KVS_ONE / 2 + (size_t)bb * SKS * AW + h * HD; b.ldkv = AW;
                        b.O = OC + (size_t)(TP + bb * 64) * DM + h * HD; b.P0 = PAST; b.skv = SKS; b.nrows = 64; }
                    att::sb_block(b, lds, g_wave); }
            } else if (EN(3) && kind == 2) {
                for (int u = vcu; u < NCHUNK * GH; u += G) gla::g1_unit(u / GH, u % GH, WSP(bf16_t, WS_Z), PIN(22), PIN(23), WSP(float, WS_GU), WSP(float, WS_GDEC), lds, g_wave);
            }
            SEAM(base + 1);
        }
        if (EN(4) && IN(base + 2) && kind == 2) {
            unsigned char* ws = PWS();
            const int tid = opaque_tid();
            if (vcu < 144) gla::g2_tile(vcu, WSP(float, WS_GU), WSP(float, WS_GDEC), PIN(7), POUT() + O_GSP, POUT() + O_GSS, lds, tid);
            SEAM(base + 2);
        }
        if (IN(base + 3)) {
            unsigned char* ws = PWS();
            if (EN(5) && kind == 2) for (int u = vcu; u < NCHUNK * GH; u += G) gla::g3_unit(u / GH, u % GH, WSP(bf16_t, WS_Z), PIN(22), PIN(23), WSP(float, WS_GU), PIN(25), PIN(24), WSP(bf16_t, WS_OC), lds, g_wave);
            const float* outp = POUT(); const float* lfc = PIN(4);
            const int nfox = kind == 0 ? 480 : 0, total = nfox + 160;
            auto get = [&](int n, att::Blk& b) {
                int type, a0, a1;
                if (n < nfox) { if (n < 384) { type = 0; a0 = n % NH; a1 = 31 - n / NH; } else { type = 1; a0 = (n - 384) / NH; a1 = (n - 384) % NH; } }
                else { const int m = n - nfox; if (m < 128) { type = 2; a0 = m / 32; a1 = m % 32; } else { type = 3; a0 = (m - 128) / MH; a1 = (m - 128) % MH; } }
                bf16_t* Z = WSP(bf16_t, WS_Z); bf16_t* OC = WSP(bf16_t, WS_OC);
                b.ldq = ZLD; b.ldo = DM; b.lf0 = b.lf1 = nullptr; b.n0 = 0; b.bmode = 0; b.qq = b.kq = nullptr; b.jlo = 0;
                if (type == 0) { const int h = a0, qb = a1; b.Q = Z + (size_t)qb * 256 * ZLD + h * HD; b.K = Z + AW + h * HD; b.V = Z + 2 * AW + h * HD; b.ldkv = ZLD; b.O = OC + (size_t)qb * 256 * DM + h * HD;
                    b.P0 = qb * 256; b.skv = TP; b.nrows = 256; b.bmode = 1; b.lf0 = outp + O_FLP + (size_t)j * TP * NH + h; b.n0 = 1 << 30;
                    b.qq = WSP(unsigned, WS_CTL) + CW_QQ + ((j * 32 + qb) * NH + h) * 4; b.kq = WSP(unsigned, WS_CTL) + CW_KQ + j * 64 + h * 4; }
                else if (type == 1) { const int bb = a0, h = a1; const bf16_t* fk = WSP(bf16_t, WS_KVF) + (size_t)(2 * j) * (KVS_ONE / 2);
                    b.Q = Z + (size_t)(TP + bb * 64) * ZLD + h * HD; b.K = fk + (size_t)bb * SKS * AW + h * HD; b.V = fk + KVS_ONE / 2 + (size_t)bb * SKS * AW + h * HD; b.ldkv = AW;
                    b.O = OC + (size_t)(TP + bb * 64) * DM + h * HD; b.P0 = PAST; b.skv = SKS; b.nrows = 64; b.bmode = 1; b.lf0 = lfc + ((size_t)j * NB + bb) * PAST * NH + h; b.n0 = PAST; b.lf1 = outp + O_FLS + (size_t)j * TS * NH + (size_t)bb * 64 * NH + h; }
                else if (type == 2) { const int h4 = a0, qb = a1; const bf16_t* mkb = WSP(bf16_t, WS_MKVB) + (size_t)L * NMEM * 1024;
                    b.Q = Z + (size_t)qb * 256 * ZLD + 4608 + h4 * HD; b.K = mkb + h4 * HD; b.V = mkb + MEMW + h4 * HD; b.ldkv = 1024; b.O = OC + (size_t)qb * 256 * DM + AW + h4 * HD;
                    b.P0 = 1 << 20; b.skv = NMEM; b.nrows = 256; }
                else { const int bb = a0, h4 = a1; const bf16_t* mck = WSP(bf16_t, WS_MEMC) + (size_t)(2 * L) * (MEMC_ONE / 2);
                    b.Q = Z + (size_t)(TP + bb * 64) * ZLD + 4608 + h4 * HD; b.K = mck + (size_t)bb * NMEM * MEMW + h4 * HD; b.V = mck + MEMC_ONE / 2 + (size_t)bb * NMEM * MEMW + h4 * HD; b.ldkv = MEMW;
                    b.O = OC + (size_t)(TP + bb * 64) * DM + AW + h4 * HD; b.P0 = 1 << 20; b.skv = NMEM; b.nrows = 64; }
            };
            unsigned* qhead = WSP(unsigned, WS_CTL) + CW_QUEUE + 64 * L;
            auto fetch = [&]() -> int { if (opaque_tid() == 0) MISC[16] = __hip_atomic_fetch_add(qhead, 1u, __ATOMIC_RELAXED, __HIP_MEMORY_SCOPE_AGENT); __syncthreads(); const int v = (int)MISC[16]; __syncthreads(); return __builtin_amdgcn_readfirstlane(v); };
            if (EN(6)) {
                att::Blk cur, nxt; int ic = fetch();
                if (ic < total) {
                    get(ic, cur); cur.bsel = 0; att::prepare_bias(cur, lds, g_wave);
                    att::Seam S; att::att_prime(cur, lds, S, g_wave);
                    for (;;) { const int in_ = fetch(); const bool more = in_ < total;
                        if (more) { get(in_, nxt); nxt.bsel = cur.bsel ^ 1; att::prepare_bias(nxt, lds, g_wave); } else nxt = cur;
                        att::att_block(cur, nxt, lds, S, g_wave);
                        if (!more) break; cur = nxt; }
                }
            }
            SEAM(base + 3);
        }
        for (int q = 4; q <= 8; ++q) {
            if (!IN(base + q)) continue;
            unsigned char* ws = PWS();
            const bool dn = q >= 7;
            float* rssw = WSP(float, WS_RSS) + (dn ? 0 : (size_t)MT * 32);
            const int SP = dn ? 16 : 8;
            if (q == 4 || q == 7) {
                if (EN(7)) {
                const int tid = opaque_tid();
                const int K = dn ? DFF : DM; const char* Ab = dn ? (const char*)WSP(bf16_t, WS_U) : (const char*)WSP(bf16_t, WS_OC);
                const char* Bb = dn ? (const char*)(WSP(bf16_t, WS_WDN) + (size_t)L * DM * DFF) : (const char*)(WSP(bf16_t, WS_WOUT) + (size_t)L * DM * DM);
                { pg8::Sched S; S.nM = TP / 256; S.nN = DM / 256; S.nwg = S.nM * S.nN; S.G = G; S.c = bx; S.nextra = 0;
                  S.A = Ab; S.B = Bb; S.tA = (size_t)256 * K * 2; S.tB = (size_t)256 * K * 2; S.Ae = S.Be = nullptr; S.tAe = S.tBe = 0;
                  pg8::EpiRes E{WSP(float, WS_X), WSP(bf16_t, WS_XB), rssw};
                  pg8::gemm_phase<pg8::EpiRes, pg8::Sched>((LAS unsigned char*)lds_raw, K, K, K, S, E, tid); }
                { pg8::SchedSplit S; S.S = SP; S.nu = 16 * SP; S.G = G; S.c = bx; S.A = Ab; S.B = Bb; S.tA = (size_t)256 * K * 2; S.tB = (size_t)256 * K * 2; S.kbytes = (size_t)(K / SP) * 2;
                  pg8::EpiPart E{WSP(float, WS_GU)};
                  pg8::gemm_phase<pg8::EpiPart, pg8::SchedSplit>((LAS unsigned char*)lds_raw, K / SP, K, K, S, E, tid); }
                }
            } else if (q == 5 || q == 8) {
                if (EN(8)) {
                const int tid = opaque_tid(), lane = tid & 63, wave = tid >> 6;
                float* X = WSP(float, WS_X); bf16_t* XB = WSP(bf16_t, WS_XB); const float* part = WSP(float, WS_GU);
                for (int r = vcu; r < TS; r += G) { const size_t o = (size_t)(TP + r) * DM + tid * 4; const float* pp = part + (size_t)r * DM + tid * 4;
                    f32x4 a = *(const f32x4*)(X + o); f32x4 p[16];
#pragma unroll
                    for (int s = 0; s < 16; ++s) p[s] = s < SP ? *(const f32x4*)(pp + (size_t)s * TS * DM) : (f32x4){0.f, 0.f, 0.f, 0.f};
#pragma unroll
                    for (int s = 0; s < 16; ++s) a += p[s];
                    *(f32x4*)(X + o) = a; u32x2 w = {cvtpk(a[0], a[1]), cvtpk(a[2], a[3])}; *(u32x2*)(XB + o) = w;
                    const float ss = wave_sum((a[0] * a[0] + a[1] * a[1]) + (a[2] * a[2] + a[3] * a[3]));
                    if (lane < 4) rssw[(size_t)(TP + r) * 32 + wave + 8 * lane] = lane == 0 ? ss : 0.f; }
                }
            } else {
                if (EN(9)) {
                const int tid = opaque_tid();
                pg8::Sched S; S.nM = MT / 256; S.nN = DFF / 256; S.nwg = S.nM * S.nN; S.G = G; S.c = bx; S.nextra = 0;
                S.A = (const char*)WSP(bf16_t, WS_XB); S.B = (const char*)(WSP(bf16_t, WS_WUP) + (size_t)L * DFF * DM); S.tA = (size_t)256 * DM * 2; S.tB = (size_t)256 * DM * 2; S.Ae = S.Be = nullptr; S.tAe = S.tBe = 0;
                pg8::EpiUp E{WSP(bf16_t, WS_U), WSP(float, WS_RSS) + (size_t)MT * 32};
                pg8::gemm_phase<pg8::EpiUp, pg8::Sched>((LAS unsigned char*)lds_raw, DM, DM, DM, S, E, tid);
                }
            }
            SEAM(base + q);
        }
    }
    if (EN(10) && IN(PH_FINAL)) {
        unsigned char* ws = PWS(); float* out = POUT();
        const int tid = opaque_tid(), lane = tid & 63, wave = tid >> 6, gw = vcu * 8 + wave, NGW = G * 8;
        const float* g = PIN(14); const float* X = WSP(float, WS_X); const float* RSA = WSP(float, WS_RSS);
        for (int m = gw; m < MT; m += NGW) {
            const float rstd = rsqrtf(wave_sum(lane < 32 ? RSA[(size_t)m * 32 + lane] : 0.f) * (1.0f / DM) + RMS_EPS); float* dst = m < TP ? out + O_YP + (size_t)m * DM : out + O_YS + (size_t)(m - TP) * DM;
#pragma unroll
            for (int q = 0; q < 8; ++q) { const int o = q * 256 + lane * 4; const f32x4 v = *(const f32x4*)(X + (size_t)m * DM + o), gg = *(const f32x4*)(g + o); *(f32x4*)(dst + o) = v * rstd * gg; }
        }
    }
#undef IN
#undef SEAM
#undef GRID_BAR
}

extern "C" void kernel_launch(void* const* d_in, const int* in_sizes, int n_in, void* d_out, int out_size, void* d_ws, size_t ws_size, hipStream_t stream) {
    static int grid = 0;
    if (grid == 0) {
        if (n_in != 29 || (size_t)out_size != O_END || ws_size < WS_END) { fprintf(stderr, "kernel_launch: unexpected shapes (n_in %d, out %d vs %zu, ws %zu vs %zu); nothing launched\n", n_in, out_size, (size_t)O_END, ws_size, (size_t)WS_END); grid = -1; return; }
        int dev = 0, cus = 0, per_cu = 0;
        if (hipGetDevice(&dev) != hipSuccess || hipDeviceGetAttribute(&cus, hipDeviceAttributeMultiprocessorCount, dev) != hipSuccess) { grid = -1; return; }
        if (hipFuncSetAttribute((const void*)trunk_fwd, hipFuncAttributeMaxDynamicSharedMemorySize, LDS_BYTES) != hipSuccess) { fprintf(stderr, "kernel_launch: hipFuncSetAttribute failed\n"); grid = -1; return; }
        if (hipOccupancyMaxActiveBlocksPerMultiprocessor(&per_cu, (const void*)trunk_fwd, 512, LDS_BYTES) != hipSuccess || per_cu < 1) fprintf(stderr, "kernel_launch: occupancy query reports %d workgroups per CU\n", per_cu);
        (void)hipGetLastError();
        grid = cus;
    }
    if (grid < 0) return;
    if (hipMemsetAsync((char*)d_ws + WS_CTL, 0, CTL_BYTES, stream) != hipSuccess) return;
    Args a{};
    for (int i = 0; i < 29; ++i) a.in[i] = (const float*)d_in[i];
    a.out = (float*)d_out; a.ws = (unsigned char*)d_ws;
#if MK_PER_PHASE
    for (int p = 0; p < PH_END; ++p) {
        if (p >= 1 && p < PH_FINAL) { const int L = (p - 1) / PPL, q = (p - 1) % PPL, kind = L % 3; if ((q == 1 && kind == 0) || (q == 2 && kind != 2)) continue; }
        a.ph_lo = p; a.ph_hi = p + 1;
        hipLaunchKernelGGL(trunk_fwd, dim3(grid), dim3(512), LDS_BYTES, stream, a);
#ifdef PROBE_LO
        if (p == PROBE_HI - 1) for (int pp = PROBE_LO; pp < PROBE_HI; ++pp) { a.ph_lo = pp; a.ph_hi = pp + 1; hipLaunchKernelGGL(trunk_fwd, dim3(grid), dim3(512), LDS_BYTES, stream, a); }
#endif
    }
#else
    a.ph_lo = 0; a.ph_hi = PH_END;
    hipLaunchKernelGGL(trunk_fwd, dim3(grid), dim3(512), LDS_BYTES, stream, a);
#endif
}
```

Baseline: 4.706 ms.

## Overlap weight and KV-cache conversion with later phases via work queues

```diff
diff --git a/kernel.hip b/kernel.hip
--- a/kernel.hip
+++ b/kernel.hip
@@ -55,11 +55,13 @@
 constexpr size_t WS_MEMH = WS_MEMC + 8 * MEMC_ONE;
 constexpr size_t WS_MKVB = WS_MEMH + (size_t)NLAYER * NMEM * DM * 2;
 constexpr size_t WS_RSS = WS_MKVB + (size_t)NLAYER * NMEM * 1024 * 2;
-constexpr size_t WS_END = WS_RSS + (size_t)2 * MT * 32 * 4;
+constexpr size_t WS_FL = WS_RSS + (size_t)2 * MT * 32 * 4;
+constexpr size_t WS_END = WS_FL + (size_t)MT * NH * 4;
 
 constexpr int CW_BAR = 4096;
 constexpr int CW_QUEUE = 8192;
 constexpr int CW_KQ = 12288;
+constexpr int CW_CONV = 20480;
 constexpr int CW_QQ = 16384;
 
 constexpr int LDS_WORK = 136 * 1024;
@@ -89,6 +91,7 @@
     return v;
 }
 __device__ __forceinline__ float log_sigmoidf(float x) { return fminf(x, 0.f) - log1pf(expf(-fabsf(x))); }
+__device__ __forceinline__ float log_sigmoid_fast(float x) { return fminf(x, 0.f) - __logf(1.f + __expf(-fabsf(x))); }
 __device__ __forceinline__ int opaque_tid_w(int wave) { int l; asm volatile("v_mbcnt_lo_u32_b32 %0, -1, 0\n\tv_mbcnt_hi_u32_b32 %0, -1, %0" : "=v"(l)); return wave * 64 + l; }
 #define opaque_tid() opaque_tid_w(g_wave)
 template <class T> __device__ __forceinline__ T* launder_s(T* p) { asm volatile("" : "+s"(p)); return p; }
@@ -187,11 +190,12 @@
 }
 struct EpiIn {
     static constexpr bool PERM = true, AFTER_DRAIN = false;
-    bf16_t* z; const float* rss; float* out; bf16_t* kvb; bf16_t* mkvb; const float* bfg; unsigned* ctl; int kind, j;
+    bf16_t* z; const float* rss; float* out; bf16_t* kvb; bf16_t* mkvb; const float* bfg; unsigned* ctl; float* fl; float* dup; int kind, j, ml;
     __device__ __forceinline__ void operator()(const f32x4 (&acc)[2][2][4][2], const Unit& u, int wr, int wc, int fr, int fq) const {
+        asm volatile("" : "+v"(fr), "+v"(fq));
         const int row0 = u.pm * BM + wr * 64 + fr, colt = u.pn * BM, col0 = colt + wc * 32 + 8 * fq;
         if (u.g != 0) {
-            const int e = u.g - 1; const bool isv = colt >= MEMW; float* of = out + (isv ? O_MVP : O_MKP) + (size_t)e * NMEM * MEMW; bf16_t* ob = mkvb + (size_t)e * NMEM * 1024;
+            const int e = ml; const bool isv = colt >= MEMW; float* of = out + (isv ? O_MVP : O_MKP) + (size_t)e * NMEM * MEMW; bf16_t* ob = mkvb + (size_t)e * NMEM * 1024;
 #pragma unroll
             for (int ai = 0; ai < 2; ++ai)
 #pragma unroll
@@ -208,7 +212,6 @@
         const size_t ocache = kind == 0 ? (smp ? (kt ? O_FKS : O_FVS) + (size_t)j * TS * AW : (kt ? O_FKP : O_FVP) + (size_t)j * TP * AW) : (smp ? (kt ? O_SKS : O_SVS) : (kt ? O_SKP : O_SVP));
         float* oc = out + ocache; bf16_t* kvs = kvb + (kt ? 0 : KVS_ONE / 2);
         const bool lft = kind == 0 && colt == 5120 && wc == 0 && fq < 2;
-        float* lfo = out + (smp ? O_FLS + (size_t)j * TS * NH : O_FLP + (size_t)j * TP * NH);
         const bool nrm = kind == 0 && !smp && colt < 2 * AW;
         float nmx[2] = {0.f, 0.f};
 #pragma unroll
@@ -220,12 +223,25 @@
                     *(u32x4*)(z + (size_t)row * ZLD + c) = w;
                     if (nrm) { float q = (v0[0] * v0[0] + v0[1] * v0[1]) + (v0[2] * v0[2] + v0[3] * v0[3]) + (v1[0] * v1[0] + v1[1] * v1[1]) + (v1[2] * v1[2] + v1[3] * v1[3]);
                         q += __shfl_xor(q, 16); q += __shfl_xor(q, 32); nmx[bj] = fmaxf(nmx[bj], q); }
-                    if (kt || vt) { const int cc = c - cbase; float* o = oc + (size_t)rr * AW + cc; *(f32x4*)o = v0; *(f32x4*)(o + 4) = v1;
+                    if (kt || vt) { const int cc = c - cbase; float* o = oc + (size_t)rr * AW + cc; __builtin_nontemporal_store(v0, (f32x4*)o); __builtin_nontemporal_store(v1, (f32x4*)(o + 4));
+#ifdef PROBE_DUPKV
+                        { float* o2 = dup + (size_t)row * AW + cc + (kt ? 0 : (size_t)MT * AW); *(f32x4*)o2 = v0; *(f32x4*)(o2 + 4) = v1; }
+#endif
                         if (smp) *(u32x4*)(kvs + ((size_t)(rr >> 6) * SKS + PAST + (rr & 63)) * AW + cc) = w; }
-                    if (lft && bj == 0) {
-                        float* o = lfo + (size_t)rr * NH;
-#pragma unroll
-                        for (int e = 0; e < 8; ++e) { const int h = 8 * fq + e; if (h < NH) o[h] = log_sigmoidf((e < 4 ? v0[e & 3] : v1[e & 3]) + bfg[h]); } } } }
+                } }
+        if (lft) {
+            float bb[8];
+#pragma unroll
+            for (int e = 0; e < 8; ++e) bb[e] = bfg[(8 * fq + e) % NH];
+#pragma unroll
+            for (int ai = 0; ai < 2; ++ai)
+#pragma unroll
+                for (int m = 0; m < 4; ++m) { const int row = row0 + ai * HALF + m * 16; const float sc = rs[ai][m]; float* o = fl + (size_t)row * NH + 8 * fq;
+                    f32x4 v0 = acc[ai][0][m][0] * sc, v1 = acc[ai][0][m][1] * sc;
+#pragma unroll
+                    for (int e = 0; e < 4; ++e) { v0[e] += bb[e]; v1[e] += bb[4 + e]; }
+                    *(f32x4*)o = v0; if (fq == 0) *(f32x4*)(o + 4) = v1; }
+        }
         if (nrm) {
 #pragma unroll
             for (int bj = 0; bj < 2; ++bj) { float q = nmx[bj]; q = fmaxf(q, __shfl_xor(q, 1)); q = fmaxf(q, __shfl_xor(q, 2)); q = fmaxf(q, __shfl_xor(q, 4)); q = fmaxf(q, __shfl_xor(q, 8));
@@ -467,7 +483,7 @@
 }
 
 struct Blk { const bf16_t* Q; const bf16_t* K; const bf16_t* V; bf16_t* O; int ldq, ldkv, ldo; int P0, skv, nrows; int bmode; const float* lf0; int n0; const float* lf1;
-             const unsigned* qq; const unsigned* kq; int jlo, bsel; };
+             const unsigned* qq; const unsigned* kq; int jlo, bsel, pre0; };
 struct Seam { bf16x8 qr[8]; bf16x8 st_v0, st_v1, st_k0, st_k1; };
 __device__ __forceinline__ int blk_jhi(const Blk& b) { int j = (b.P0 + QB - 1) / KVBLK + 1; const int m = b.skv / KVBLK; return j > m ? m : j; }
 
@@ -479,7 +495,7 @@
     if (b.bmode == 0) { for (int k = tid; k < nk; k += 512) bos[k] = 0.f; __syncthreads(); return; }
     float v[16]; float tot = 0.f; const int k0 = tid * 16; const bool in = k0 < nk;
 #pragma unroll
-    for (int i = 0; i < 16; ++i) { const int k = k0 + i; v[i] = in ? (k < b.n0 ? b.lf0[(size_t)k * NH] : b.lf1[(size_t)(k - b.n0) * NH]) : 0.f; tot += v[i]; }
+    for (int i = 0; i < 16; ++i) { const int k = k0 + i; float x = 0.f; if (in) { if (k < b.n0) { x = b.lf0[(size_t)k * NH]; if (b.pre0) x = log_sigmoid_fast(x); } else x = log_sigmoid_fast(b.lf1[(size_t)(k - b.n0) * NH]); } v[i] = x; tot += x; }
     float inc = tot;
 #pragma unroll
     for (int o = 1; o < 64; o <<= 1) { const float y = __shfl_down(inc, o); if (lane + o < 64) inc += y; }
@@ -709,7 +725,7 @@
         for (int s = half * 32; s < half * 32 + 32; ++s) { float a = b;
 #pragma unroll
             for (int j = 0; j < 16; ++j) a += glow[s * 16 + j] * w[j];
-            g += log_sigmoidf(a) * (1.0f / 16.0f); G[s * GDK + k] = g; }
+            g += (fminf(a, 0.f) - __logf(1.f + __expf(-fabsf(a)))) * (1.0f / 16.0f); G[s * GDK + k] = g; }
         if (half == 0) tot[k] = g;
     }
     __syncthreads();
@@ -870,7 +886,7 @@
     const float* src = W + (size_t)(k0 + (lane >> 5)) * N + (ok ? nn : 0);
     float v[32];
 #pragma unroll
-    for (int i = 0; i < 32; ++i) v[i] = src[(size_t)(2 * i) * N];
+    for (int i = 0; i < 32; ++i) v[i] = __builtin_nontemporal_load(src + (size_t)(2 * i) * N);
     if (gain) {
 #pragma unroll
         for (int i = 0; i < 32; ++i) v[i] *= gain[k0 + 2 * i + (lane >> 5)];
@@ -889,7 +905,7 @@
 __device__ __forceinline__ void cvt_row2(const float* s0, bf16_t* d0, const float* s1, bf16_t* d1, int lane) {
     f32x4 a[NF4], b[NF4];
 #pragma unroll
-    for (int q = 0; q < NF4; ++q) { a[q] = *(const f32x4*)(s0 + q * 256 + lane * 4); b[q] = *(const f32x4*)(s1 + q * 256 + lane * 4); }
+    for (int q = 0; q < NF4; ++q) { a[q] = __builtin_nontemporal_load((const f32x4*)(s0 + q * 256 + lane * 4)); b[q] = __builtin_nontemporal_load((const f32x4*)(s1 + q * 256 + lane * 4)); }
 #pragma unroll
     for (int q = 0; q < NF4; ++q) { u32x2 w = {cvtpk(a[q][0], a[q][1]), cvtpk(a[q][2], a[q][3])}; *(u32x2*)(d0 + q * 256 + lane * 4) = w;
         u32x2 x = {cvtpk(b[q][0], b[q][1]), cvtpk(b[q][2], b[q][3])}; *(u32x2*)(d1 + q * 256 + lane * 4) = x; }
@@ -911,6 +927,41 @@
 #define PIN(k) ((const float*)(const GAS float*)ptab_raw(lds, (k)))
 #define POUT() ((float*)(GAS float*)ptab_raw(lds, 29))
 #define PWS() ((unsigned char*)(GAS unsigned char*)ptab_raw(lds, 30))
+#define WSP(T, off) ((T*)(ws + (off)))
+
+__device__ __forceinline__ int queue_fetch(unsigned* qhead, volatile LAS unsigned* MISC, int g_wave) {
+    if (opaque_tid() == 0) MISC[16] = __hip_atomic_fetch_add(qhead, 1u, __ATOMIC_RELAXED, __HIP_MEMORY_SCOPE_AGENT);
+    __syncthreads(); const int v = (int)MISC[16]; __syncthreads(); return __builtin_amdgcn_readfirstlane(v);
+}
+__device__ __forceinline__ void convert_layer_weights(int L, char* lds, unsigned char* ws, unsigned* qh, volatile LAS unsigned* MISC, int g_wave) {
+    const int kind = L % 3, j = L / 3, tid = opaque_tid(), lane = tid & 63, wave = tid >> 6;
+    const float* win = kind == 0 ? PIN(16) + (size_t)j * DM * 5132 : (kind == 1 ? PIN(19) : PIN(21)); const int nin = kind == 0 ? 5132 : (kind == 1 ? 5120 : 5136);
+    const float* wout = kind == 0 ? PIN(18) + (size_t)j * DM * DM : (kind == 1 ? PIN(20) : PIN(26));
+    const float* wup = PIN(27) + (size_t)L * DM * DFF; const float* wdn = PIN(28) + (size_t)L * DFF * DM; const float* wkv = PIN(15) + (size_t)L * DM * 1024;
+    const float* gmix = PIN(11) + L * DM; const float* gmlp = PIN(12) + L * DM;
+    const int n0 = 32 * ((nin + 31) / 32), n1 = n0 + 32 * 64, n2 = n1 + 32 * 256, n3 = n2 + 128 * 64, total = n3 + 32 * 32, nchunks = (total + 63) / 64;
+    float* scr = (float*)(lds + wave * 16384);
+    for (;;) {
+        const int chunk = queue_fetch(qh, MISC, g_wave); if (chunk >= nchunks) break;
+        for (int i = 0; i < 8; ++i) { const int it = chunk * 64 + wave * 8 + i; if (it >= total) break;
+            const float* W; int K, N, kd, li; bf16_t* WT; const float* gain;
+            if (it < n0) { W = win; K = DM; N = nin; WT = WSP(bf16_t, WS_WIN) + (size_t)L * ZLD * DM; kd = kind; gain = gmix; li = it; }
+            else if (it < n1) { W = wout; K = DM; N = DM; WT = WSP(bf16_t, WS_WOUT) + (size_t)L * DM * DM; kd = 1; gain = nullptr; li = it - n0; }
+            else if (it < n2) { W = wup; K = DM; N = DFF; WT = WSP(bf16_t, WS_WUP) + (size_t)L * DFF * DM; kd = 1; gain = gmlp; li = it - n1; }
+            else if (it < n3) { W = wdn; K = DFF; N = DM; WT = WSP(bf16_t, WS_WDN) + (size_t)L * DM * DFF; kd = 1; gain = nullptr; li = it - n2; }
+            else { W = wkv; K = DM; N = 1024; WT = WSP(bf16_t, WS_WMKV) + (size_t)L * 1024 * DM; kd = 1; gain = nullptr; li = it - n3; }
+            tr_item(W, K, N, WT, kd, gain, scr, li, lane); }
+    }
+}
+__device__ __forceinline__ void convert_kv_cache(const float* ck, const float* cv, bf16_t* dk, bf16_t* dv, unsigned* qh, volatile LAS unsigned* MISC, int g_wave) {
+    const int tid = opaque_tid(), lane = tid & 63, wave = tid >> 6;
+    for (;;) {
+        const int chunk = queue_fetch(qh, MISC, g_wave); if (chunk >= NB * PAST / 64) break;
+#pragma unroll 2
+        for (int i = 0; i < 8; ++i) { const int r = chunk * 64 + wave * 8 + i; const size_t so = (size_t)r * AW, dof = ((size_t)(r / PAST) * SKS + (r % PAST)) * AW;
+            cvt_row2<6>(ck + so, dk + dof, cv + so, dv + dof, lane); }
+    }
+}
 
 __global__ void __launch_bounds__(512, 2) trunk_fwd(Args args) {
     extern __shared__ __attribute__((aligned(16))) unsigned char lds_raw[];
@@ -932,22 +983,12 @@
     const int lo = args.ph_lo, hi = args.ph_hi;
 #define IN(k) (lo <= (k) && (k) < hi)
 #define SEAM(k) do { if ((k) + 1 < hi) GRID_BAR(); } while (0)
-#define WSP(T, off) ((T*)(ws + (off)))
 
     if (EN(0) && IN(0)) {
         unsigned char* ws = PWS();
         const int tid = opaque_tid(), lane = tid & 63, wave = tid >> 6, gw = vcu * 8 + wave, NGW = G * 8;
         float* scr = (float*)(lds + wave * 16384);
-        for (int L = 0; L < NLAYER; ++L) {
-            const int kind = L % 3, j = L / 3;
-            const float* win = kind == 0 ? PIN(16) + (size_t)j * DM * 5132 : (kind == 1 ? PIN(19) : PIN(21)); const int nin = kind == 0 ? 5132 : (kind == 1 ? 5120 : 5136);
-            const float* wout = kind == 0 ? PIN(18) + (size_t)j * DM * DM : (kind == 1 ? PIN(20) : PIN(26));
-            for (int it = gw; it < 32 * ((nin + 31) / 32); it += NGW) tr_item(win, DM, nin, WSP(bf16_t, WS_WIN) + (size_t)L * ZLD * DM, kind, PIN(11) + L * DM, scr, it, lane);
-            for (int it = gw; it < 32 * 64; it += NGW) tr_item(wout, DM, DM, WSP(bf16_t, WS_WOUT) + (size_t)L * DM * DM, 1, nullptr, scr, it, lane);
-            for (int it = gw; it < 32 * 256; it += NGW) tr_item(PIN(27) + (size_t)L * DM * DFF, DM, DFF, WSP(bf16_t, WS_WUP) + (size_t)L * DFF * DM, 1, PIN(12) + L * DM, scr, it, lane);
-            for (int it = gw; it < 128 * 64; it += NGW) tr_item(PIN(28) + (size_t)L * DFF * DM, DFF, DM, WSP(bf16_t, WS_WDN) + (size_t)L * DM * DFF, 1, nullptr, scr, it, lane);
-            for (int it = gw; it < 32 * 32; it += NGW) tr_item(PIN(15) + (size_t)L * DM * 1024, DM, 1024, WSP(bf16_t, WS_WMKV) + (size_t)L * 1024 * DM, 1, nullptr, scr, it, lane);
-        }
+        convert_layer_weights(0, lds, ws, WSP(unsigned, WS_CTL) + CW_CONV, MISC, g_wave);
         { const float* xp = PIN(0); const float* xs = PIN(1); float* X = WSP(float, WS_X); bf16_t* XB = WSP(bf16_t, WS_XB); float* RSA = WSP(float, WS_RSS);
         for (int m = gw; m < MT; m += NGW) {
             const float* src = m < TP ? xp + (size_t)m * DM : xs + (size_t)(m - TP) * DM; float ss = 0.f;
@@ -967,11 +1008,8 @@
             for (int q = 0; q < 8; ++q) { const f32x4 gg = *(const f32x4*)(g + q * 256 + lane * 4); u32x2 w = {cvtpk(v[q][0] * rstd * gg[0], v[q][1] * rstd * gg[1]), cvtpk(v[q][2] * rstd * gg[2], v[q][3] * rstd * gg[3])};
                 *(u32x2*)(MEMH + ((size_t)i * NMEM + r) * DM + q * 256 + lane * 4) = w; } } }
         { const float* ck = PIN(2); const float* cv = PIN(3); bf16_t* KVF = WSP(bf16_t, WS_KVF);
-        for (int it = gw; it < 2 * NB * PAST; it += NGW) { const int jj = it / (NB * PAST), r = it % (NB * PAST); const size_t so = ((size_t)jj * NB * PAST + r) * AW, dof = ((size_t)(r / PAST) * SKS + (r % PAST)) * AW;
-            cvt_row2<6>(ck + so, KVF + (size_t)(2 * jj) * (KVS_ONE / 2) + dof, cv + so, KVF + (size_t)(2 * jj + 1) * (KVS_ONE / 2) + dof, lane); } }
-        { const float* ck = PIN(5); const float* cv = PIN(6); bf16_t* KVS = WSP(bf16_t, WS_KVS);
         for (int r = gw; r < NB * PAST; r += NGW) { const size_t so = (size_t)r * AW, dof = ((size_t)(r / PAST) * SKS + (r % PAST)) * AW;
-            cvt_row2<6>(ck + so, KVS + dof, cv + so, KVS + KVS_ONE / 2 + dof, lane); } }
+            cvt_row2<6>(ck + so, KVF + dof, cv + so, KVF + KVS_ONE / 2 + dof, lane); } }
         { const float* ck = PIN(8); const float* cv = PIN(9); bf16_t* MEMC = WSP(bf16_t, WS_MEMC);
         for (int it = gw; it < NLAYER * NB * NMEM; it += NGW) { const int L = it / (NB * NMEM), r = it % (NB * NMEM); const size_t so = ((size_t)L * NB * NMEM + r) * MEMW, dof = (size_t)r * MEMW;
             cvt_row2<2>(ck + so, MEMC + (size_t)(2 * L) * (MEMC_ONE / 2) + dof, cv + so, MEMC + (size_t)(2 * L + 1) * (MEMC_ONE / 2) + dof, lane); } }
@@ -983,10 +1021,10 @@
         if (EN(1) && IN(base + 0)) {
             unsigned char* ws = PWS();
             const int tid = opaque_tid();
-            pg8::Sched S; S.nM = MT / 256; S.nN = kind == 1 ? 20 : 21; S.nwg = S.nM * S.nN; S.G = G; S.c = bx; S.nextra = L == 0 ? 16 : 0;
+            pg8::Sched S; S.nM = MT / 256; S.nN = kind == 1 ? 20 : 21; S.nwg = S.nM * S.nN; S.G = G; S.c = bx; S.nextra = 4;
             S.A = (const char*)WSP(bf16_t, WS_XB); S.B = (const char*)(WSP(bf16_t, WS_WIN) + (size_t)L * ZLD * DM); S.tA = (size_t)256 * DM * 2; S.tB = (size_t)256 * DM * 2;
-            S.Ae = (const char*)WSP(bf16_t, WS_MEMH); S.Be = (const char*)WSP(bf16_t, WS_WMKV); S.tAe = (size_t)NMEM * DM * 2; S.tBe = (size_t)256 * DM * 2;
-            pg8::EpiIn E; E.z = WSP(bf16_t, WS_Z); E.rss = WSP(float, WS_RSS); E.out = POUT(); E.mkvb = WSP(bf16_t, WS_MKVB); E.kind = kind; E.j = j; E.ctl = (unsigned*)WSP(unsigned, WS_CTL);
+            S.Ae = (const char*)(WSP(bf16_t, WS_MEMH) + (size_t)L * NMEM * DM); S.Be = (const char*)(WSP(bf16_t, WS_WMKV) + (size_t)L * 1024 * DM); S.tAe = 0; S.tBe = (size_t)256 * DM * 2;
+            pg8::EpiIn E; E.z = WSP(bf16_t, WS_Z); E.rss = WSP(float, WS_RSS); E.out = POUT(); E.mkvb = WSP(bf16_t, WS_MKVB); E.kind = kind; E.j = j; E.ml = L; E.ctl = (unsigned*)WSP(unsigned, WS_CTL); E.fl = WSP(float, WS_FL); E.dup = WSP(float, WS_GU);
             E.kvb = kind == 0 ? WSP(bf16_t, WS_KVF) + (size_t)(2 * j) * (KVS_ONE / 2) : WSP(bf16_t, WS_KVS); E.bfg = PIN(17) + j * NH;
             pg8::gemm_phase<pg8::EpiIn, pg8::Sched>((LAS unsigned char*)lds_raw, DM, DM, DM, S, E, tid);
             SEAM(base + 0);
@@ -995,7 +1033,7 @@
             unsigned char* ws = PWS();
             if (EN(2) && kind == 1) {
                 bf16_t* Z = WSP(bf16_t, WS_Z); bf16_t* OC = WSP(bf16_t, WS_OC); bf16_t* KVS = WSP(bf16_t, WS_KVS);
-                for (int n = vcu; n < 480; n += G) { att::Blk b; b.ldq = ZLD; b.ldo = DM; b.bmode = 0; b.lf0 = b.lf1 = nullptr; b.n0 = 0; b.qq = b.kq = nullptr; b.jlo = 0; b.bsel = 0;
+                for (int n = vcu; n < 480; n += G) { att::Blk b; b.ldq = ZLD; b.ldo = DM; b.bmode = 0; b.lf0 = b.lf1 = nullptr; b.n0 = 0; b.qq = b.kq = nullptr; b.jlo = 0; b.bsel = 0; b.pre0 = 0;
                     if (n < 384) { const int h = n / 32, qb = n % 32; b.Q = Z + (size_t)qb * 256 * ZLD + h * HD; b.K = Z + AW + h * HD; b.V = Z + 2 * AW + h * HD; b.ldkv = ZLD;
                         b.O = OC + (size_t)qb * 256 * DM + h * HD; b.P0 = qb * 256; b.skv = TP; b.nrows = 256; }
                     else { const int m = n - 384, bb = m / NH, h = m % NH; b.Q = Z + (size_t)(TP + bb * 64) * ZLD + h * HD; b.K = KVS + (size_t)bb * SKS * AW + h * HD; b.V = KVS + KVS_ONE / 2 + (size_t)bb * SKS * AW + h * HD; b.ldkv = AW;
@@ -1010,25 +1048,32 @@
             unsigned char* ws = PWS();
             const int tid = opaque_tid();
             if (vcu < 144) gla::g2_tile(vcu, WSP(float, WS_GU), WSP(float, WS_GDEC), PIN(7), POUT() + O_GSP, POUT() + O_GSS, lds, tid);
+            __syncthreads();
+            convert_kv_cache(PIN(2) + (size_t)NB * PAST * AW, PIN(3) + (size_t)NB * PAST * AW, WSP(bf16_t, WS_KVF) + 2 * (KVS_ONE / 2), WSP(bf16_t, WS_KVF) + 3 * (KVS_ONE / 2), WSP(unsigned, WS_CTL) + CW_CONV + 64 * 5, MISC, g_wave);
             SEAM(base + 2);
         }
         if (IN(base + 3)) {
             unsigned char* ws = PWS();
             if (EN(5) && kind == 2) for (int u = vcu; u < NCHUNK * GH; u += G) gla::g3_unit(u / GH, u % GH, WSP(bf16_t, WS_Z), PIN(22), PIN(23), WSP(float, WS_GU), PIN(25), PIN(24), WSP(bf16_t, WS_OC), lds, g_wave);
-            const float* outp = POUT(); const float* lfc = PIN(4);
+            float* outp = POUT(); const float* lfc = PIN(4); const float* FL = WSP(float, WS_FL);
+            if (kind == 0) {
+                const int tid = opaque_tid();
+                for (int e = vcu * 512 + tid; e < MT * NH; e += G * 512) { const float v = log_sigmoidf(FL[e]);
+                    if (e < TP * NH) outp[O_FLP + (size_t)j * TP * NH + e] = v; else outp[O_FLS + (size_t)j * TS * NH + (e - TP * NH)] = v; }
+            }
             const int nfox = kind == 0 ? 480 : 0, total = nfox + 160;
             auto get = [&](int n, att::Blk& b) {
                 int type, a0, a1;
                 if (n < nfox) { if (n < 384) { type = 0; a0 = n % NH; a1 = 31 - n / NH; } else { type = 1; a0 = (n - 384) / NH; a1 = (n - 384) % NH; } }
                 else { const int m = n - nfox; if (m < 128) { type = 2; a0 = m / 32; a1 = m % 32; } else { type = 3; a0 = (m - 128) / MH; a1 = (m - 128) % MH; } }
                 bf16_t* Z = WSP(bf16_t, WS_Z); bf16_t* OC = WSP(bf16_t, WS_OC);
-                b.ldq = ZLD; b.ldo = DM; b.lf0 = b.lf1 = nullptr; b.n0 = 0; b.bmode = 0; b.qq = b.kq = nullptr; b.jlo = 0;
+                b.ldq = ZLD; b.ldo = DM; b.lf0 = b.lf1 = nullptr; b.n0 = 0; b.bmode = 0; b.qq = b.kq = nullptr; b.jlo = 0; b.pre0 = 0;
                 if (type == 0) { const int h = a0, qb = a1; b.Q = Z + (size_t)qb * 256 * ZLD + h * HD; b.K = Z + AW + h * HD; b.V = Z + 2 * AW + h * HD; b.ldkv = ZLD; b.O = OC + (size_t)qb * 256 * DM + h * HD;
-                    b.P0 = qb * 256; b.skv = TP; b.nrows = 256; b.bmode = 1; b.lf0 = outp + O_FLP + (size_t)j * TP * NH + h; b.n0 = 1 << 30;
+                    b.P0 = qb * 256; b.skv = TP; b.nrows = 256; b.bmode = 1; b.lf0 = FL + h; b.n0 = 1 << 30; b.pre0 = 1;
                     b.qq = WSP(unsigned, WS_CTL) + CW_QQ + ((j * 32 + qb) * NH + h) * 4; b.kq = WSP(unsigned, WS_CTL) + CW_KQ + j * 64 + h * 4; }
                 else if (type == 1) { const int bb = a0, h = a1; const bf16_t* fk = WSP(bf16_t, WS_KVF) + (size_t)(2 * j) * (KVS_ONE / 2);
                     b.Q = Z + (size_t)(TP + bb * 64) * ZLD + h * HD; b.K = fk + (size_t)bb * SKS * AW + h * HD; b.V = fk + KVS_ONE / 2 + (size_t)bb * SKS * AW + h * HD; b.ldkv = AW;
-                    b.O = OC + (size_t)(TP + bb * 64) * DM + h * HD; b.P0 = PAST; b.skv = SKS; b.nrows = 64; b.bmode = 1; b.lf0 = lfc + ((size_t)j * NB + bb) * PAST * NH + h; b.n0 = PAST; b.lf1 = outp + O_FLS + (size_t)j * TS * NH + (size_t)bb * 64 * NH + h; }
+                    b.O = OC + (size_t)(TP + bb * 64) * DM + h * HD; b.P0 = PAST; b.skv = SKS; b.nrows = 64; b.bmode = 1; b.lf0 = lfc + ((size_t)j * NB + bb) * PAST * NH + h; b.n0 = PAST; b.lf1 = FL + (size_t)(TP + bb * 64) * NH + h; }
                 else if (type == 2) { const int h4 = a0, qb = a1; const bf16_t* mkb = WSP(bf16_t, WS_MKVB) + (size_t)L * NMEM * 1024;
                     b.Q = Z + (size_t)qb * 256 * ZLD + 4608 + h4 * HD; b.K = mkb + h4 * HD; b.V = mkb + MEMW + h4 * HD; b.ldkv = 1024; b.O = OC + (size_t)qb * 256 * DM + AW + h4 * HD;
                     b.P0 = 1 << 20; b.skv = NMEM; b.nrows = 256; }
@@ -1037,7 +1082,7 @@
                     b.O = OC + (size_t)(TP + bb * 64) * DM + AW + h4 * HD; b.P0 = 1 << 20; b.skv = NMEM; b.nrows = 64; }
             };
             unsigned* qhead = WSP(unsigned, WS_CTL) + CW_QUEUE + 64 * L;
-            auto fetch = [&]() -> int { if (opaque_tid() == 0) MISC[16] = __hip_atomic_fetch_add(qhead, 1u, __ATOMIC_RELAXED, __HIP_MEMORY_SCOPE_AGENT); __syncthreads(); const int v = (int)MISC[16]; __syncthreads(); return __builtin_amdgcn_readfirstlane(v); };
+            auto fetch = [&]() -> int { return queue_fetch(qhead, MISC, g_wave); };
             if (EN(6)) {
                 att::Blk cur, nxt; int ic = fetch();
                 if (ic < total) {
@@ -1049,6 +1094,7 @@
                         if (!more) break; cur = nxt; }
                 }
             }
+            if (L == 0) convert_kv_cache(PIN(5), PIN(6), WSP(bf16_t, WS_KVS), WSP(bf16_t, WS_KVS) + KVS_ONE / 2, WSP(unsigned, WS_CTL) + CW_CONV + 64 * 4, MISC, g_wave);
             SEAM(base + 3);
         }
         for (int q = 4; q <= 8; ++q) {
@@ -1091,6 +1137,7 @@
                 S.A = (const char*)WSP(bf16_t, WS_XB); S.B = (const char*)(WSP(bf16_t, WS_WUP) + (size_t)L * DFF * DM); S.tA = (size_t)256 * DM * 2; S.tB = (size_t)256 * DM * 2; S.Ae = S.Be = nullptr; S.tAe = S.tBe = 0;
                 pg8::EpiUp E{WSP(bf16_t, WS_U), WSP(float, WS_RSS) + (size_t)MT * 32};
                 pg8::gemm_phase<pg8::EpiUp, pg8::Sched>((LAS unsigned char*)lds_raw, DM, DM, DM, S, E, tid);
+                if (L + 1 < NLAYER) convert_layer_weights(L + 1, lds, ws, WSP(unsigned, WS_CTL) + CW_CONV + 64 * (L + 1), MISC, g_wave);
                 }
             }
             SEAM(base + q);
@@ -1103,7 +1150,7 @@
         for (int m = gw; m < MT; m += NGW) {
             const float rstd = rsqrtf(wave_sum(lane < 32 ? RSA[(size_t)m * 32 + lane] : 0.f) * (1.0f / DM) + RMS_EPS); float* dst = m < TP ? out + O_YP + (size_t)m * DM : out + O_YS + (size_t)(m - TP) * DM;
 #pragma unroll
-            for (int q = 0; q < 8; ++q) { const int o = q * 256 + lane * 4; const f32x4 v = *(const f32x4*)(X + (size_t)m * DM + o), gg = *(const f32x4*)(g + o); *(f32x4*)(dst + o) = v * rstd * gg; }
+            for (int q = 0; q < 8; ++q) { const int o = q * 256 + lane * 4; const f32x4 v = *(const f32x4*)(X + (size_t)m * DM + o), gg = *(const f32x4*)(g + o); __builtin_nontemporal_store(v * rstd * gg, (f32x4*)(dst + o)); }
         }
     }
 #undef IN
```

Result: faster. 4.531 ms (-3.7%).
